# Kernel tuning notes

Measured on AMD Instinct MI355X. Metric: run time of the kernel, lower is better.

## Reference

```python
"""One inference step of a hybrid streaming encoder (Hymba-style parallel head groups).

Each layer: x -> RMSNorm(pre) -> ONE combined input projection whose columns are split into
  RG-LRU group  : x-path (D_RG) -> causal depthwise conv (width 4) -> RG-LRU scan;  SiLU gate path (D_RG)
  Conformer group: GLU value+gate (2*D_CV) -> causal depthwise conv (width 31) -> LayerNorm -> swish
                   -> pointwise projection;  SiLU gate path (D_CV)
-> concat of gated branch outputs (D_MIX) -> ONE output projection -> RMSNorm(post) -> residual add.
16 learned meta tokens are prepended to the new (prompt) streams and dropped from y_prompt.

Inputs:
  x_prompt       (BATCH, SEQ, D_MODEL)
  x_sample       (DEC_BATCH, DEC_SEQ, D_MODEL)
  state_rg_h     (DEPTH, DEC_BATCH, D_RG)              RG-LRU hidden state
  state_rg_conv  (DEPTH, DEC_BATCH, RG_CONV-1, D_RG)   last 3 inputs of the RG-LRU short conv
  state_cv_conv  (DEPTH, DEC_BATCH, CV_CONV-1, D_CV)   last 30 inputs of the Conformer depthwise conv
  weights (leading DEPTH axis except meta_tokens (N_META, D_MODEL)).
Outputs (tuple):
  y_prompt (BATCH, SEQ, D_MODEL), y_sample (DEC_BATCH, DEC_SEQ, D_MODEL),
  new_rg_h_prompt (DEPTH, BATCH, D_RG), new_rg_conv_prompt (DEPTH, BATCH, RG_CONV-1, D_RG),
  new_cv_conv_prompt (DEPTH, BATCH, CV_CONV-1, D_CV),
  new_rg_h_sample (DEPTH, DEC_BATCH, D_RG), new_rg_conv_sample (DEPTH, DEC_BATCH, RG_CONV-1, D_RG),
  new_cv_conv_sample (DEPTH, DEC_BATCH, CV_CONV-1, D_CV)
"""
import jax, jax.numpy as jnp
from jax import lax

D_MODEL = 1024
BATCH = 16
SEQ = 2048
DEPTH = 1
DEC_BATCH = 32
DEC_SEQ = 32

N_META = 16
D_RG = 1024
N_RG_HEADS = 16
RG_HEAD_DIM = D_RG // N_RG_HEADS
RG_CONV = 4
RG_C = 8.0
D_CV = 1024
CV_CONV = 31
D_MIX = D_RG + D_CV
D_IN = 2 * D_RG + 3 * D_CV
EPS = 1e-6


def rms_norm(x, g):
    xf = x.astype(jnp.float32)
    y = xf * lax.rsqrt(jnp.mean(xf * xf, axis=-1, keepdims=True) + EPS)
    return (y * g.astype(jnp.float32)).astype(x.dtype)


def layer_norm(x, g, b):
    xf = x.astype(jnp.float32)
    mu = jnp.mean(xf, axis=-1, keepdims=True)
    xc = xf - mu
    var = jnp.mean(xc * xc, axis=-1, keepdims=True)
    y = xc * lax.rsqrt(var + EPS) * g.astype(jnp.float32) + b.astype(jnp.float32)
    return y.astype(x.dtype)


def causal_dwconv(x, buf, w, b):
    width = w.shape[0]
    xp = jnp.concatenate([buf.astype(x.dtype), x], axis=1)
    y = lax.conv_general_dilated(
        xp, w[:, None, :].astype(x.dtype), window_strides=(1,), padding='VALID',
        dimension_numbers=('NWC', 'WIO', 'NWC'), feature_group_count=x.shape[-1])
    return y + b.astype(x.dtype), xp[:, xp.shape[1] - (width - 1):]


def rg_lru(x, h0, w_a, b_a, w_x, b_x, lam):
    bsz, t_len, _ = x.shape
    xf = x.astype(jnp.float32)
    xh = xf.reshape(bsz, t_len, N_RG_HEADS, RG_HEAD_DIM)
    r = jax.nn.sigmoid(jnp.einsum('bthi,hij->bthj', xh, w_a.astype(jnp.float32)).reshape(bsz, t_len, D_RG)
                       + b_a.astype(jnp.float32))
    i = jax.nn.sigmoid(jnp.einsum('bthi,hij->bthj', xh, w_x.astype(jnp.float32)).reshape(bsz, t_len, D_RG)
                       + b_x.astype(jnp.float32))
    log_a = -RG_C * r * jax.nn.softplus(-lam.astype(jnp.float32))
    a = jnp.exp(log_a)
    bx = jnp.sqrt(-jnp.expm1(2.0 * log_a)) * (i * xf)

    def step(h, ab):
        a_t, b_t = ab
        h = a_t * h + b_t
        return h, h

    h_last, hs = lax.scan(step, h0.astype(jnp.float32), (a.swapaxes(0, 1), bx.swapaxes(0, 1)))
    return hs.swapaxes(0, 1).astype(x.dtype), h_last.astype(h0.dtype)


def hybrid_layer(x, rg_buf, rg_h, cv_buf, pre_g, w_in, rg_cw, rg_cb, rg_wa, rg_ba, rg_wx, rg_bx, rg_lam,
                 cv_cw, cv_cb, cv_lg, cv_lb, cv_w2, cv_b2, w_out, post_g):
    xn = rms_norm(x, pre_g)
    u = jnp.einsum('btd,de->bte', xn, w_in.astype(x.dtype))
    xr, gr, cv_v, cv_g, gc = jnp.split(u, [D_RG, 2 * D_RG, 2 * D_RG + D_CV, 2 * D_RG + 2 * D_CV], axis=-1)
    xr, rg_buf_new = causal_dwconv(xr, rg_buf, rg_cw, rg_cb)
    hr, rg_h_new = rg_lru(xr, rg_h, rg_wa, rg_ba, rg_wx, rg_bx, rg_lam)
    y_r = hr * jax.nn.silu(gr)
    v = cv_v * jax.nn.sigmoid(cv_g)
    v, cv_buf_new = causal_dwconv(v, cv_buf, cv_cw, cv_cb)
    v = jax.nn.silu(layer_norm(v, cv_lg, cv_lb))
    y_c = (jnp.einsum('btc,ce->bte', v, cv_w2.astype(x.dtype)) + cv_b2.astype(x.dtype)) * jax.nn.silu(gc)
    y = jnp.einsum('btm,md->btd', jnp.concatenate([y_r, y_c], axis=-1), w_out.astype(x.dtype))
    return x + rms_norm(y, post_g), rg_buf_new, rg_h_new, cv_buf_new


def setup_inputs(seed: int = 0) -> dict:
    key = jax.random.key(seed)
    ks = jax.random.split(key, 24)
    f32 = jnp.float32
    nrm = lambda k, s, sc: jax.random.normal(k, s, f32) * sc
    u = jax.random.uniform(ks[12], (DEPTH, D_RG), f32, 0.9, 0.999)
    a0 = u ** (1.0 / RG_C)
    lam = jnp.log(a0) - jnp.log1p(-a0)
    return {
        'x_prompt': nrm(ks[0], (BATCH, SEQ, D_MODEL), 1.0),
        'x_sample': nrm(ks[1], (DEC_BATCH, DEC_SEQ, D_MODEL), 1.0),
        'state_rg_h': nrm(ks[2], (DEPTH, DEC_BATCH, D_RG), 0.5),
        'state_rg_conv': nrm(ks[3], (DEPTH, DEC_BATCH, RG_CONV - 1, D_RG), 1.0),
        'state_cv_conv': nrm(ks[4], (DEPTH, DEC_BATCH, CV_CONV - 1, D_CV), 0.5),
        'meta_tokens': nrm(ks[5], (N_META, D_MODEL), 1.0),
        'pre_norm_g': 1.0 + nrm(ks[6], (DEPTH, D_MODEL), 0.02),
        'w_in': nrm(ks[7], (DEPTH, D_MODEL, D_IN), D_MODEL ** -0.5),
        'rg_conv_w': nrm(ks[8], (DEPTH, RG_CONV, D_RG), RG_CONV ** -0.5),
        'rg_conv_b': nrm(ks[9], (DEPTH, D_RG), 0.02),
        'rg_wa': nrm(ks[10], (DEPTH, N_RG_HEADS, RG_HEAD_DIM, RG_HEAD_DIM), RG_HEAD_DIM ** -0.5),
        'rg_ba': nrm(ks[11], (DEPTH, D_RG), 0.02),
        'rg_wx': nrm(ks[13], (DEPTH, N_RG_HEADS, RG_HEAD_DIM, RG_HEAD_DIM), RG_HEAD_DIM ** -0.5),
        'rg_bx': nrm(ks[14], (DEPTH, D_RG), 0.02),
        'rg_lambda': lam,
        'cv_conv_w': nrm(ks[15], (DEPTH, CV_CONV, D_CV), CV_CONV ** -0.5),
        'cv_conv_b': nrm(ks[16], (DEPTH, D_CV), 0.02),
        'cv_ln_g': 1.0 + nrm(ks[17], (DEPTH, D_CV), 0.02),
        'cv_ln_b': nrm(ks[18], (DEPTH, D_CV), 0.02),
        'cv_w_pw2': nrm(ks[19], (DEPTH, D_CV, D_CV), D_CV ** -0.5),
        'cv_b_pw2': nrm(ks[20], (DEPTH, D_CV), 0.02),
        'w_out': nrm(ks[21], (DEPTH, D_MIX, D_MODEL), D_MIX ** -0.5),
        'post_norm_g': 1.0 + nrm(ks[22], (DEPTH, D_MODEL), 0.02),
    }


def reference(x_prompt, x_sample, state_rg_h, state_rg_conv, state_cv_conv, meta_tokens, pre_norm_g, w_in,
              rg_conv_w, rg_conv_b, rg_wa, rg_ba, rg_wx, rg_bx, rg_lambda, cv_conv_w, cv_conv_b, cv_ln_g,
              cv_ln_b, cv_w_pw2, cv_b_pw2, w_out, post_norm_g):
    bsz = x_prompt.shape[0]
    dt = x_prompt.dtype
    hp = jnp.concatenate([jnp.broadcast_to(meta_tokens.astype(dt)[None], (bsz, N_META, D_MODEL)), x_prompt], axis=1)
    hs = x_sample
    p_rgh, p_rgc, p_cvc, s_rgh, s_rgc, s_cvc = [], [], [], [], [], []
    for l in range(DEPTH):
        w = (pre_norm_g[l], w_in[l], rg_conv_w[l], rg_conv_b[l], rg_wa[l], rg_ba[l], rg_wx[l], rg_bx[l],
             rg_lambda[l], cv_conv_w[l], cv_conv_b[l], cv_ln_g[l], cv_ln_b[l], cv_w_pw2[l], cv_b_pw2[l],
             w_out[l], post_norm_g[l])
        hp, rgc, rgh, cvc = hybrid_layer(
            hp, jnp.zeros((bsz, RG_CONV - 1, D_RG), dt), jnp.zeros((bsz, D_RG), dt),
            jnp.zeros((bsz, CV_CONV - 1, D_CV), dt), *w)
        p_rgh.append(rgh); p_rgc.append(rgc); p_cvc.append(cvc)
        hs, rgc, rgh, cvc = hybrid_layer(hs, state_rg_conv[l], state_rg_h[l], state_cv_conv[l], *w)
        s_rgh.append(rgh); s_rgc.append(rgc); s_cvc.append(cvc)
    y_prompt = hp[:, N_META:]
    y_sample = hs
    return (y_prompt, y_sample, jnp.stack(p_rgh), jnp.stack(p_rgc), jnp.stack(p_cvc),
            jnp.stack(s_rgh), jnp.stack(s_rgc), jnp.stack(s_cvc))
```

## Files before the change

kernel.hip:

```cpp
#include <hip/hip_runtime.h>
#include <hip/hip_cooperative_groups.h>
#include <cstdio>
#include <cstdint>
namespace cg = cooperative_groups;
namespace pg8 {
#define PG8_LAS __attribute__((address_space(3)))
typedef unsigned short bf16_t;
typedef short bf16x8 __attribute__((ext_vector_type(8)));
typedef float f32x4 __attribute__((ext_vector_type(4)));
typedef unsigned u32x4 __attribute__((ext_vector_type(4)));
constexpr int BM = 256, BK = 64, HALF = 128, HTB = HALF * BK * 2  , STAGE_BYTES = 8 * HTB, NXCD = 8, WGM = 8;

__host__ __device__ __forceinline__ int lds_byte(int r, int c) { const int st = (r >> 4) * 2 + (c >> 5), rr = r & 15, cc = c & 31, ob = rr * 64 + cc * 2; return st * 1024 + (ob ^ (((ob >> 9) & 1) << 5)); }
__host__ __device__ __forceinline__ void stage_rc(int b, int& R, int& C) { const int st = b / 1024, sb = b % 1024, swz = sb ^ (((sb >> 9) & 1) << 5); R = (st >> 1) * 16 + swz / 64; C = (st & 1) * 32 + (swz % 64) / 2; }
__host__ __device__ __forceinline__ int perm32(int rho) { const int n = rho >> 4, i = rho & 15; return 8 * (i >> 2) + 4 * n + (i & 3); }

struct Unit { int pm, pn; };
struct Gemm { const bf16_t* A; const bf16_t* Bt; int M, N, K; };

struct StaticOrder {
    int nM, nN, nwg, G, c;
    __host__ __device__ void init(int M, int N, int G_, int c_) { nM = M / BM; nN = N / BM; nwg = nM * nN; G = G_; c = c_; }
    __host__ __device__ bool next(int i, Unit& u) const {
        const long L = (long)i * G + c; if (L >= nwg) return false;
        int wgid = (int)L; { const int q = nwg / NXCD, r = nwg % NXCD, xcd = wgid % NXCD, off = wgid / NXCD; wgid = (xcd < r ? xcd * (q + 1) : r * (q + 1) + (xcd - r) * q) + off; }
        const int nig = WGM * nN, gid = wgid / nig, fm = gid * WGM, gsz = (nM - fm) < WGM ? (nM - fm) : WGM;
        u.pm = fm + ((wgid % nig) % gsz); u.pn = (wgid % nig) / gsz; return true;
    }
    __device__ __forceinline__ void a_ready(const Unit&) const {}
    __device__ __forceinline__ void done(const Unit&) const {}
};

__device__ __forceinline__ unsigned cvt_pk_bf16(float lo, float hi) { unsigned r; asm volatile("v_cvt_pk_bf16_f32 %0, %1, %2" : "=v"(r) : "v"(lo), "v"(hi)); return r; }
template <class Epi, class Sched, bool ALIGN_EPI = false, bool SP2 = false>
__device__ __forceinline__ void gemm_phase(PG8_LAS unsigned char* lds, const Gemm g, const Sched& S, const Epi& E) {
    const int tid = threadIdx.x, wid = __builtin_amdgcn_readfirstlane(tid >> 6), lane = tid & 63, wr = wid >> 2, wc = wid & 3, fr = lane & 15, fq = lane >> 4;
    const int K = g.K, nt = K / BK;
    unsigned voffA[2], voffB[2];
#pragma unroll
    for (int i = 0; i < 2; ++i) { int R, C; stage_rc(tid * 16 + i * 8192, R, C); const int Rb = Epi::PERM ? ((R & ~31) + perm32(R & 31)) : R;
        voffA[i] = (unsigned)(R * K + C) * 2u; voffB[i] = (unsigned)(Rb * K + C) * 2u; }
    const size_t kstep = (size_t)(BK * 2);
    const size_t hstep = (size_t)HALF * K * 2;
    const size_t tstep = 2 * hstep;
    const unsigned ldsw = (unsigned)wid * 1024u;
    const int aoff = lds_byte(wr * 64 + fr, fq * 8), boff = lds_byte(wc * 32 + fr, fq * 8);
#define PG8_SA(b, h) (((b) * 2 + (h)) * HTB)
#define PG8_SB(b, h) ((4 + (b) * 2 + (h)) * HTB)
#define PG8_STAGE(bufoff, gbase, voff) do { _Pragma("unroll") for (int _i = 0; _i < 2; ++_i) \
        __builtin_amdgcn_global_load_lds((const unsigned*)((const char*)(gbase) + (voff)[_i]), (PG8_LAS unsigned*)(lds + (bufoff) + ldsw + _i * 8192), 16, 0, 0); } while (0)
#define PG8_LDA(dst, b, h) do { _Pragma("unroll") for (int m = 0; m < 4; ++m) _Pragma("unroll") for (int k = 0; k < 2; ++k) dst[m][k] = *(const PG8_LAS bf16x8*)(lds + PG8_SA(b, h) + aoff + m * 2048 + k * 1024); } while (0)
#define PG8_LDB(dst, b, h) do { _Pragma("unroll") for (int n = 0; n < 2; ++n) _Pragma("unroll") for (int k = 0; k < 2; ++k) dst[n][k] = *(const PG8_LAS bf16x8*)(lds + PG8_SB(b, h) + boff + n * 2048 + k * 1024); } while (0)
#define PG8_MMA(ai, bj, At, Bt) do { __builtin_amdgcn_s_setprio(1); _Pragma("unroll") for (int m = 0; m < 4; ++m) _Pragma("unroll") for (int n = 0; n < 2; ++n) _Pragma("unroll") for (int k = 0; k < 2; ++k) \
        acc[ai][bj][m][n] = __builtin_amdgcn_mfma_f32_16x16x32_bf16(Bt[n][k], At[m][k], acc[ai][bj][m][n], 0, 0, 0); __builtin_amdgcn_s_setprio(0); } while (0)
#define PG8_WAIT_V(n) asm volatile("s_waitcnt vmcnt(" #n ")" ::: "memory")
#define PG8_WAIT_L(n) asm volatile("s_waitcnt lgkmcnt(" #n ")" ::: "memory")
#define PG8_BAR __builtin_amdgcn_s_barrier()
#define PG8_SCHED __builtin_amdgcn_sched_barrier(0)
    Unit cur, nxt; int ui = 0;
    if (!S.next(0, cur)) return;
    f32x4 acc[2][2][4][2];
#pragma unroll
    for (int a = 0; a < 2; ++a)
#pragma unroll
        for (int b = 0; b < 2; ++b)
#pragma unroll
            for (int m = 0; m < 4; ++m)
#pragma unroll
                for (int n = 0; n < 2; ++n) acc[a][b][m][n] = (f32x4){0.f, 0.f, 0.f, 0.f};
    bf16x8 At[4][2], B0[2][2], B1[2][2];
    const char* cA = (const char*)g.A + (size_t)cur.pm * tstep; const char* cB = (const char*)g.Bt + (size_t)cur.pn * tstep;
    S.a_ready(cur);
    if constexpr (SP2) {
        PG8_STAGE(PG8_SB(0, 0), cB, voffB); PG8_STAGE(PG8_SB(0, 1), cB + hstep, voffB); PG8_STAGE(PG8_SA(0, 0), cA, voffA); PG8_STAGE(PG8_SA(0, 1), cA + hstep, voffA);
        if (wr == 1) PG8_BAR;
        PG8_WAIT_V(2); PG8_BAR;
        PG8_STAGE(PG8_SB(1, 0), cB + kstep, voffB); PG8_STAGE(PG8_SA(1, 0), cA + kstep, voffA); PG8_STAGE(PG8_SB(1, 1), cB + hstep + kstep, voffB);
        PG8_WAIT_V(6); PG8_BAR;
    } else {
        PG8_STAGE(PG8_SB(0, 0), cB, voffB); PG8_STAGE(PG8_SA(0, 0), cA, voffA); PG8_STAGE(PG8_SB(0, 1), cB + hstep, voffB); PG8_STAGE(PG8_SA(0, 1), cA + hstep, voffA);
        if (wr == 1) PG8_BAR;
        PG8_WAIT_V(4); PG8_BAR;
        PG8_STAGE(PG8_SB(1, 0), cB + kstep, voffB); PG8_STAGE(PG8_SA(1, 0), cA + kstep, voffA); PG8_STAGE(PG8_SB(1, 1), cB + hstep + kstep, voffB);
        PG8_WAIT_V(6); PG8_BAR;
    }
    for (;;) {
        const bool has_next = S.next(ui + 1, nxt);
        const char* nA = has_next ? (const char*)g.A + (size_t)nxt.pm * tstep : cA; const char* nB = has_next ? (const char*)g.Bt + (size_t)nxt.pn * tstep : cB;
        for (int t = 0; t < nt; t += 2) {
            const bool last = (t == nt - 2);
            const char* a1 = cA + (size_t)(t + 1) * kstep;
            const char* a2 = last ? nA : cA + (size_t)(t + 2) * kstep; const char* b2 = last ? nB : cB + (size_t)(t + 2) * kstep;
            const char* a3 = a2 + kstep; const char* b3 = b2 + kstep;
            if (last && has_next) S.a_ready(nxt);
            if constexpr (SP2) {
            PG8_LDB(B0, 0, 0); PG8_LDB(B1, 0, 1); PG8_SCHED; PG8_LDA(At, 0, 0); PG8_STAGE(PG8_SA(1, 1), a1 + hstep, voffA);
            PG8_WAIT_V(8); PG8_WAIT_L(0); PG8_BAR; PG8_MMA(0, 0, At, B0); PG8_MMA(0, 1, At, B1); PG8_BAR; PG8_SCHED;
            PG8_LDA(At, 0, 1); PG8_STAGE(PG8_SB(0, 0), b2, voffB); PG8_STAGE(PG8_SB(0, 1), b2 + hstep, voffB); PG8_STAGE(PG8_SA(0, 0), a2, voffA);
            PG8_WAIT_V(8); PG8_WAIT_L(0); PG8_BAR; PG8_MMA(1, 0, At, B0); PG8_MMA(1, 1, At, B1); PG8_BAR; PG8_SCHED;
            PG8_LDB(B0, 1, 0); PG8_LDB(B1, 1, 1); PG8_SCHED; PG8_LDA(At, 1, 0); PG8_STAGE(PG8_SA(0, 1), a2 + hstep, voffA);
            PG8_WAIT_V(8); PG8_WAIT_L(0); PG8_BAR; PG8_MMA(0, 0, At, B0); PG8_MMA(0, 1, At, B1); PG8_BAR; PG8_SCHED;
            PG8_LDA(At, 1, 1); PG8_STAGE(PG8_SB(1, 0), b3, voffB); PG8_STAGE(PG8_SB(1, 1), b3 + hstep, voffB); PG8_STAGE(PG8_SA(1, 0), a3, voffA);
            PG8_WAIT_V(8); PG8_WAIT_L(0); PG8_BAR; PG8_MMA(1, 0, At, B0); PG8_MMA(1, 1, At, B1); PG8_BAR; PG8_SCHED;
            } else {
            PG8_LDB(B0, 0, 0); PG8_SCHED; PG8_LDA(At, 0, 0); PG8_STAGE(PG8_SA(1, 1), a1 + hstep, voffA);
            PG8_WAIT_L(8); PG8_BAR; PG8_WAIT_L(0); PG8_MMA(0, 0, At, B0); PG8_BAR; PG8_SCHED;
            PG8_LDB(B1, 0, 1); PG8_STAGE(PG8_SB(0, 0), b2, voffB);
            PG8_BAR; PG8_WAIT_L(0); PG8_MMA(0, 1, At, B1); PG8_BAR;
            PG8_LDA(At, 0, 1); PG8_STAGE(PG8_SA(0, 0), a2, voffA);
            PG8_BAR; PG8_WAIT_L(0); PG8_MMA(1, 0, At, B0); PG8_BAR; PG8_SCHED;
            PG8_STAGE(PG8_SB(0, 1), b2 + hstep, voffB);
            PG8_WAIT_V(6); PG8_BAR; PG8_MMA(1, 1, At, B1); PG8_BAR;
            PG8_LDB(B0, 1, 0); PG8_SCHED; PG8_LDA(At, 1, 0); PG8_STAGE(PG8_SA(0, 1), a2 + hstep, voffA);
            PG8_WAIT_L(8); PG8_BAR; PG8_WAIT_L(0); PG8_MMA(0, 0, At, B0); PG8_BAR; PG8_SCHED;
            PG8_LDB(B1, 1, 1); PG8_STAGE(PG8_SB(1, 0), b3, voffB);
            PG8_BAR; PG8_WAIT_L(0); PG8_MMA(0, 1, At, B1); PG8_BAR;
            PG8_LDA(At, 1, 1); PG8_STAGE(PG8_SA(1, 0), a3, voffA);
            PG8_BAR; PG8_WAIT_L(0); PG8_MMA(1, 0, At, B0); PG8_BAR; PG8_SCHED;
            PG8_STAGE(PG8_SB(1, 1), b3 + hstep, voffB);
            PG8_WAIT_V(6); PG8_BAR; PG8_MMA(1, 1, At, B1); PG8_BAR;
            }
        }
        if constexpr (ALIGN_EPI) { if (wr == 0) PG8_BAR; }
        if constexpr (!Epi::AFTER_DRAIN) { E(acc, cur, wr, wc, fr, fq); S.done(cur); }
        if (!has_next) break;
#pragma unroll
        for (int a = 0; a < 2; ++a)
#pragma unroll
            for (int b = 0; b < 2; ++b)
#pragma unroll
                for (int m = 0; m < 4; ++m)
#pragma unroll
                    for (int n = 0; n < 2; ++n) acc[a][b][m][n] = (f32x4){0.f, 0.f, 0.f, 0.f};
        cur = nxt; cA = nA; cB = nB; ++ui;
        if constexpr (ALIGN_EPI) { if (wr == 1) PG8_BAR; }
    }
    PG8_WAIT_V(0);
    if constexpr (!ALIGN_EPI) { if (wr == 0) PG8_BAR; }
    PG8_BAR;
    if constexpr (Epi::AFTER_DRAIN) { E.fused(acc, cur, wr, wc, fr, fq, lds, wid, lane); S.done(cur); }
#undef PG8_SA
#undef PG8_SB
#undef PG8_STAGE
#undef PG8_LDA
#undef PG8_LDB
#undef PG8_MMA
#undef PG8_WAIT_V
#undef PG8_WAIT_L
#undef PG8_BAR
#undef PG8_SCHED
}
}

#ifndef PG8_SP2
#define PG8_SP2 true
#endif
#ifndef PG8_ALIGN
#define PG8_ALIGN true
#endif

constexpr int DM = 1024, NB = 16, SEQ = 2048, NMETA = 16, TP = SEQ + NMETA;
constexpr int DB = 32, DS = 32;
constexpr int MP = NB * TP, MS = DB * DS, M = MP + MS;
constexpr int DIN = 5120, DMIX = 2048;
constexpr int NSEQ = NB + DB;
constexpr float EPS = 1e-6f;
static_assert(M % 256 == 0, "M tiles");

constexpr size_t MiB = 1u << 20;
constexpr size_t ACT = (size_t)M * 1024 * 2;
constexpr size_t WS_WIN = 1 * MiB, WS_W2 = 11 * MiB, WS_WOUT = 13 * MiB;
constexpr size_t WS_XN = 20 * MiB;
constexpr size_t WS_XR = WS_XN + ACT, WS_GR = WS_XR + ACT, WS_V = WS_GR + ACT, WS_GC = WS_V + ACT, WS_YCAT = WS_GC + ACT;
constexpr size_t WS_END = WS_YCAT + 2 * ACT;
constexpr size_t WS_Y = WS_XR;

constexpr size_t O_YP = 0, O_YS = (size_t)NB * SEQ * DM, O_RGH_P = O_YS + (size_t)MS * DM, O_RGC_P = O_RGH_P + NB * 1024,
                 O_CVC_P = O_RGC_P + NB * 3 * 1024, O_RGH_S = O_CVC_P + NB * 30 * 1024, O_RGC_S = O_RGH_S + DB * 1024,
                 O_CVC_S = O_RGC_S + DB * 3 * 1024, O_END = O_CVC_S + DB * 30 * 1024;

constexpr int LDS_BYTES = 147456;

#define GAS __attribute__((address_space(1)))
#define LAS __attribute__((address_space(3)))
typedef unsigned short bf16;
typedef unsigned v4u __attribute__((ext_vector_type(4)));
typedef unsigned v2u __attribute__((ext_vector_type(2)));
typedef float f32x4 __attribute__((ext_vector_type(4)));
typedef float f32x2 __attribute__((ext_vector_type(2)));
typedef short bf16x8 __attribute__((ext_vector_type(8)));
#define LDS_WAIT() asm volatile("s_waitcnt lgkmcnt(0)" ::: "memory")

__device__ __forceinline__ unsigned pk2(float lo, float hi) { return pg8::cvt_pk_bf16(lo, hi); }
__device__ __forceinline__ float bflo(unsigned u) { return __builtin_bit_cast(float, u << 16); }
__device__ __forceinline__ float bfhi(unsigned u) { return __builtin_bit_cast(float, u & 0xffff0000u); }
__device__ __forceinline__ float fsigmoid(float x) { return __builtin_amdgcn_rcpf(1.0f + __builtin_amdgcn_exp2f(-1.4426950408889634f * x)); }
__device__ __forceinline__ float fsilu(float x) { return x * fsigmoid(x); }
__device__ __forceinline__ float wave_sum(float v) {
#pragma unroll
    for (int o = 1; o < 64; o <<= 1) v += __shfl_xor(v, o);
    return v;
}

struct Args { const float* in[23]; float* out; unsigned char* ws; int ph_lo, ph_hi; };

struct Epi1 {
    static constexpr bool PERM = true, AFTER_DRAIN = false;
    bf16 *XR, *GR, *V, *GC;
    __device__ __forceinline__ void operator()(const pg8::f32x4 (&acc)[2][2][4][2], const pg8::Unit& u, int wr, int wc, int fr, int fq) const {
        const int row0 = u.pm * 256 + wr * 64 + fr; const int pn = u.pn;
        if (pn >= 8 && pn < 16) {
            const int col0 = 128 * (pn - 8) + wc * 32 + 8 * fq;
#pragma unroll
            for (int ai = 0; ai < 2; ++ai)
#pragma unroll
                for (int m = 0; m < 4; ++m) {
                    float o[8];
#pragma unroll
                    for (int n = 0; n < 2; ++n)
#pragma unroll
                        for (int e = 0; e < 4; ++e) o[4 * n + e] = acc[ai][0][m][n][e] * fsigmoid(acc[ai][1][m][n][e]);
                    v4u w; w.x = pk2(o[0], o[1]); w.y = pk2(o[2], o[3]); w.z = pk2(o[4], o[5]); w.w = pk2(o[6], o[7]);
                    *(v4u*)(V + (size_t)(row0 + ai * 128 + m * 16) * 1024 + col0) = w;
                }
        } else {
            bf16* base; int colt; bool act;
            if (pn < 4) { base = XR; colt = pn * 256; act = false; }
            else if (pn < 8) { base = GR; colt = (pn - 4) * 256; act = true; }
            else { base = GC; colt = (pn - 16) * 256; act = true; }
            const int col0 = colt + wc * 32 + 8 * fq;
#pragma unroll
            for (int ai = 0; ai < 2; ++ai)
#pragma unroll
                for (int m = 0; m < 4; ++m) {
                    bf16* rowp = base + (size_t)(row0 + ai * 128 + m * 16) * 1024 + col0;
#pragma unroll
                    for (int bj = 0; bj < 2; ++bj) {
                        float o[8];
#pragma unroll
                        for (int n = 0; n < 2; ++n)
#pragma unroll
                            for (int e = 0; e < 4; ++e) { const float x = acc[ai][bj][m][n][e]; o[4 * n + e] = act ? fsilu(x) : x; }
                        v4u w; w.x = pk2(o[0], o[1]); w.y = pk2(o[2], o[3]); w.z = pk2(o[4], o[5]); w.w = pk2(o[6], o[7]);
                        *(v4u*)(rowp + bj * 128) = w;
                    }
                }
        }
    }
};
struct Epi2 {
    static constexpr bool PERM = true, AFTER_DRAIN = false;
    bf16* YCAT; const bf16* GC; const float* bias;
    __device__ __forceinline__ void operator()(const pg8::f32x4 (&acc)[2][2][4][2], const pg8::Unit& u, int wr, int wc, int fr, int fq) const {
        const int row0 = u.pm * 256 + wr * 64 + fr, col0 = u.pn * 256 + wc * 32 + 8 * fq;
        f32x4 bv[2][2];
#pragma unroll
        for (int bj = 0; bj < 2; ++bj)
#pragma unroll
            for (int n = 0; n < 2; ++n) bv[bj][n] = *(const f32x4*)(bias + col0 + bj * 128 + 4 * n);
#pragma unroll
        for (int ai = 0; ai < 2; ++ai)
#pragma unroll
            for (int m = 0; m < 4; ++m) {
                const size_t r = (size_t)(row0 + ai * 128 + m * 16);
#pragma unroll
                for (int bj = 0; bj < 2; ++bj) {
                    const v4u g = *(const v4u*)(GC + r * 1024 + col0 + bj * 128);
                    const f32x4 v0 = acc[ai][bj][m][0] + bv[bj][0], v1 = acc[ai][bj][m][1] + bv[bj][1];
                    v4u w; w.x = pk2(v0[0] * bflo(g.x), v0[1] * bfhi(g.x)); w.y = pk2(v0[2] * bflo(g.y), v0[3] * bfhi(g.y));
                    w.z = pk2(v1[0] * bflo(g.z), v1[1] * bfhi(g.z)); w.w = pk2(v1[2] * bflo(g.w), v1[3] * bfhi(g.w));
                    *(v4u*)(YCAT + r * 2048 + 1024 + col0 + bj * 128) = w;
                }
            }
    }
};
struct Epi3 {
    static constexpr bool PERM = false, AFTER_DRAIN = false;
    float* C;
    __device__ __forceinline__ void operator()(const pg8::f32x4 (&acc)[2][2][4][2], const pg8::Unit& u, int wr, int wc, int fr, int fq) const {
        const int row0 = u.pm * 256 + wr * 64 + fr, col0 = u.pn * 256 + wc * 32 + 4 * fq;
#pragma unroll
        for (int ai = 0; ai < 2; ++ai)
#pragma unroll
            for (int m = 0; m < 4; ++m) { float* rowp = C + (size_t)(row0 + ai * 128 + m * 16) * 1024 + col0;
#pragma unroll
                for (int bj = 0; bj < 2; ++bj)
#pragma unroll
                    for (int n = 0; n < 2; ++n) *(f32x4*)(rowp + bj * 128 + n * 16) = acc[ai][bj][m][n]; }
    }
};

constexpr size_t CTL_CNT = 0, CTL_SLOTS = 65536;
struct OrderP4 {
    int nwg, G, c;
    __device__ void init(int M_, int G_, int c_) { nwg = (M_ / 256) * 4; G = G_; c = c_; }
    __device__ bool next(int i, pg8::Unit& u) const { const int L = i * G + c; if (L >= nwg) return false; u.pm = L >> 2; u.pn = L & 3; return true; }
    __device__ __forceinline__ void a_ready(const pg8::Unit&) const {}
    __device__ __forceinline__ void done(const pg8::Unit&) const {}
};
struct EpiFinal {
    static constexpr bool PERM = false, AFTER_DRAIN = false;
    const float* xp; const float* xs; float* out; const float* g; float* slots; unsigned* cnt; LAS float* scr;
    __device__ __forceinline__ void operator()(const pg8::f32x4 (&acc)[2][2][4][2], const pg8::Unit& u, int wr, int wc, int fr, int fq) const {
        const int tid = threadIdx.x, lane = tid & 63, wid = __builtin_amdgcn_readfirstlane(tid >> 6);
        LAS float* P = scr; LAS float* S = scr + 1024;
#pragma unroll
        for (int ai = 0; ai < 2; ++ai)
#pragma unroll
            for (int m = 0; m < 4; ++m) {
                float s = 0.f;
#pragma unroll
                for (int bj = 0; bj < 2; ++bj)
#pragma unroll
                    for (int n = 0; n < 2; ++n) { const pg8::f32x4 x = acc[ai][bj][m][n]; s += (x[0] * x[0] + x[1] * x[1]) + (x[2] * x[2] + x[3] * x[3]); }
                s += __shfl_xor(s, 16); s += __shfl_xor(s, 32);
                if (fq == 0) P[(ai * 128 + wr * 64 + m * 16 + fr) * 4 + wc] = s;
            }
        asm volatile("s_waitcnt lgkmcnt(0)" ::: "memory"); __builtin_amdgcn_s_barrier(); asm volatile("" ::: "memory");
        if (tid < 256) { const f32x4 p = *(const LAS f32x4*)(P + tid * 4);
            __hip_atomic_store(slots + ((size_t)(u.pm * 256 + tid) * 4 + u.pn), (p.x + p.y) + (p.z + p.w), __ATOMIC_RELAXED, __HIP_MEMORY_SCOPE_AGENT); }
        asm volatile("s_waitcnt vmcnt(0)" ::: "memory");
        if (wid < 4 && lane == 0) __hip_atomic_fetch_add(cnt + 64 * u.pm, 1u, __ATOMIC_RELAXED, __HIP_MEMORY_SCOPE_AGENT);
        if (wid == 0) {
            unsigned spins = 0;
            while ((unsigned)__builtin_amdgcn_readfirstlane(__hip_atomic_load(cnt + 64 * u.pm, __ATOMIC_RELAXED, __HIP_MEMORY_SCOPE_AGENT)) < 16u) { __builtin_amdgcn_s_sleep(2); if (++spins > (1u << 22)) break; }
            __builtin_amdgcn_fence(__ATOMIC_ACQUIRE, "agent");
        }
        asm volatile("s_waitcnt vmcnt(0) lgkmcnt(0)" ::: "memory"); __builtin_amdgcn_s_barrier(); asm volatile("" ::: "memory");
        if (tid < 256) { const float* sl = slots + (size_t)(u.pm * 256 + tid) * 4; float t = 0.f;
#pragma unroll
            for (int q = 0; q < 4; ++q) t += __hip_atomic_load(sl + q, __ATOMIC_RELAXED, __HIP_MEMORY_SCOPE_AGENT);
            S[tid] = 1.0f / sqrtf(t * (1.f / 1024.f) + EPS); }
        asm volatile("s_waitcnt lgkmcnt(0)" ::: "memory"); __builtin_amdgcn_s_barrier(); asm volatile("" ::: "memory");
        const int col0 = u.pn * 256 + wc * 32 + 4 * fq;
        f32x4 gv[2][2];
#pragma unroll
        for (int bj = 0; bj < 2; ++bj)
#pragma unroll
            for (int n = 0; n < 2; ++n) gv[bj][n] = *(const f32x4*)(g + col0 + bj * 128 + n * 16);
#pragma unroll
        for (int ai = 0; ai < 2; ++ai)
#pragma unroll
            for (int m = 0; m < 4; ++m) {
                const int rl = ai * 128 + wr * 64 + m * 16 + fr, r = u.pm * 256 + rl; const float rs = S[rl];
                const float* xrow; float* orow; bool ok = true;
                if (r < MP) { const int b = r / TP, t = r - b * TP; ok = t >= NMETA; const size_t o = ((size_t)b * SEQ + (ok ? t - NMETA : 0)) * DM; xrow = xp + o; orow = out + O_YP + o; }
                else { const size_t o = (size_t)(r - MP) * DM; xrow = xs + o; orow = out + O_YS + o; }
                if (ok) {
#pragma unroll
                    for (int bj = 0; bj < 2; ++bj)
#pragma unroll
                        for (int n = 0; n < 2; ++n) { const f32x4 xv = *(const f32x4*)(xrow + col0 + bj * 128 + n * 16);
                            *(f32x4*)(orow + col0 + bj * 128 + n * 16) = xv + acc[ai][bj][m][n] * rs * gv[bj][n]; }
                }
                asm volatile("" ::: "memory");
            }
    }
};

__device__ __forceinline__ void p0_transpose_item(const float* W, int K, int N, bf16* WT, int k0, int n0, int dst_row0, LAS float* scr, int lane) {
#pragma unroll 8
    for (int i = 0; i < 32; ++i) { const int kk = 2 * i + (lane >> 5); scr[kk * 33 + (lane & 31)] = W[(size_t)(k0 + kk) * N + n0 + (lane & 31)]; }
    LDS_WAIT();
    const int c = lane & 7;
#pragma unroll
    for (int j = 0; j < 4; ++j) { const int n = (lane >> 3) + 8 * j; const LAS float* s = scr + (8 * c) * 33 + n;
        v4u o; o.x = pk2(s[0 * 33], s[1 * 33]); o.y = pk2(s[2 * 33], s[3 * 33]); o.z = pk2(s[4 * 33], s[5 * 33]); o.w = pk2(s[6 * 33], s[7 * 33]);
        *(v4u*)(WT + (size_t)(dst_row0 + n) * K + k0 + 8 * c) = o; }
    LDS_WAIT();
}
__device__ __forceinline__ int win_dst_row(int n) {
    if (n < 2048 || n >= 4096) return n;
    if (n < 3072) { const int c = n - 2048; return 2048 + 256 * (c >> 7) + (c & 127); }
    const int c = n - 3072; return 2048 + 256 * (c >> 7) + 128 + (c & 127);
}
__device__ __forceinline__ const float* x_row_ptr(const float* xp, const float* xs, const float* meta, int r) {
    if (r < MP) { const int b = r / TP, t = r - b * TP; return t < NMETA ? meta + (size_t)t * DM : xp + ((size_t)b * SEQ + (t - NMETA)) * DM; }
    return xs + (size_t)(r - MP) * DM;
}
__device__ __forceinline__ void p0_prologue(const Args& a, LAS unsigned char* lds, int gw, int NGW, int wave, int lane) {
    LAS float* scr = (LAS float*)(lds + wave * 16384);
    constexpr int I_IN = 16 * 160, I_W2 = 16 * 32, I_WO = 32 * 32;
    bf16* WinT = (bf16*)(a.ws + WS_WIN); bf16* W2T = (bf16*)(a.ws + WS_W2); bf16* WoT = (bf16*)(a.ws + WS_WOUT);
    for (int it = gw; it < I_IN + I_W2 + I_WO; it += NGW) {
        int r = it;
        if (r < I_IN) { const int kb = r / 160, nb = r % 160; p0_transpose_item(a.in[7], 1024, DIN, WinT, 64 * kb, 32 * nb, win_dst_row(32 * nb), scr, lane); continue; } r -= I_IN;
        if (r < I_W2) { const int kb = r / 32, nb = r % 32; p0_transpose_item(a.in[19], 1024, 1024, W2T, 64 * kb, 32 * nb, 32 * nb, scr, lane); continue; } r -= I_W2;
        { const int kb = r / 32, nb = r % 32; p0_transpose_item(a.in[21], 2048, 1024, WoT, 64 * kb, 32 * nb, 32 * nb, scr, lane); }
    }
    if (gw < 133) { if (lane == 0) *((unsigned*)(a.ws + CTL_CNT) + 64 * gw) = 0u; }
    bf16* XN = (bf16*)(a.ws + WS_XN);
    const f32x4* gp = (const f32x4*)a.in[6] + lane;
    f32x4 g[4];
#pragma unroll
    for (int j = 0; j < 4; ++j) g[j] = gp[64 * j];
    for (int r = gw; r < M; r += NGW) {
        const f32x4* xr = (const f32x4*)x_row_ptr(a.in[0], a.in[1], a.in[5], r) + lane;
        f32x4 v[4]; float s = 0.f;
#pragma unroll
        for (int j = 0; j < 4; ++j) { v[j] = xr[64 * j]; s += (v[j].x * v[j].x + v[j].y * v[j].y) + (v[j].z * v[j].z + v[j].w * v[j].w); }
        const float rstd = 1.0f / sqrtf(wave_sum(s) * (1.f / DM) + EPS);
        v2u* o8 = (v2u*)(XN + (size_t)r * DM) + lane;
#pragma unroll
        for (int j = 0; j < 4; ++j) { v2u o; o.x = pk2(v[j].x * rstd * g[j].x, v[j].y * rstd * g[j].y); o.y = pk2(v[j].z * rstd * g[j].z, v[j].w * rstd * g[j].w); o8[64 * j] = o; }
    }
}

constexpr int RG_XS = 0, RG_GS = 18944, RG_XC = 37376, RG_YS = 72192, RG_TOT = 90624, RG_CW = 98816, RG_BF = 100096;
constexpr int XS_STRIDE = 144, XC_STRIDE = 68;

__device__ __forceinline__ void rg_prefetch(v4u (&px)[3], v4u (&pg)[2], const bf16* XR, const bf16* GR, const float* rgbuf, int row0, int T, int h, int c0, int tid) {
#pragma unroll
    for (int j = 0; j < 3; ++j) {
        const int idx = tid + 512 * j, row = idx >> 3, seg = idx & 7, t = c0 - 3 + row;
        v4u v = (v4u){0u, 0u, 0u, 0u};
        if (row < 131) {
            if (t >= 0 && t < T) v = *(const v4u*)(XR + (size_t)(row0 + t) * 1024 + h * 64 + seg * 8);
            else if (t < 0 && rgbuf) { const f32x4* p = (const f32x4*)(rgbuf + (3 + t) * 1024 + h * 64 + seg * 8); const f32x4 a = p[0], b = p[1];
                v.x = pk2(a.x, a.y); v.y = pk2(a.z, a.w); v.z = pk2(b.x, b.y); v.w = pk2(b.z, b.w); }
        }
        px[j] = v;
    }
#pragma unroll
    for (int j = 0; j < 2; ++j) {
        const int idx = tid + 512 * j, row = idx >> 3, seg = idx & 7, t = c0 + row;
        v4u v = (v4u){0u, 0u, 0u, 0u};
        if (t < T) v = *(const v4u*)(GR + (size_t)(row0 + t) * 1024 + h * 64 + seg * 8);
        pg[j] = v;
    }
}

__device__ __forceinline__ void rg_item(const Args& a, LAS unsigned char* lds, int s, int h) {
    const int tid = threadIdx.x, lane = tid & 63, w = __builtin_amdgcn_readfirstlane(tid >> 6), fr = lane & 15, fq = lane >> 4;
    const bf16* XR = (const bf16*)(a.ws + WS_XR); const bf16* GR = (const bf16*)(a.ws + WS_GR); bf16* YCAT = (bf16*)(a.ws + WS_YCAT);
    int row0, T; const float* h0 = nullptr; const float* rgbuf = nullptr; float* hout;
    if (s < NB) { row0 = s * TP; T = TP; hout = a.out + O_RGH_P + (size_t)s * 1024; }
    else { const int q = s - NB; row0 = MP + q * DS; T = DS; h0 = a.in[2] + (size_t)q * 1024; rgbuf = a.in[3] + (size_t)q * 3 * 1024; hout = a.out + O_RGH_S + (size_t)q * 1024; }
    const int nch = (T + 127) >> 7;
    LAS float* cwl = (LAS float*)(lds + RG_CW);
    if (tid < 320) { const int k = tid >> 6, c = tid & 63; cwl[tid] = (k < 4) ? a.in[8][k * 1024 + h * 64 + c] : a.in[9][h * 64 + c]; }
    {
        const int mat = tid >> 8, i4 = tid & 255, k = i4 >> 2, nt = i4 & 3, ks = k >> 5, fqk = (k & 31) >> 3, e = k & 7;
        const float* wsrc = (mat ? a.in[12] : a.in[10]) + (size_t)h * 4096 + k * 64 + nt * 16;
        LAS unsigned short* dst = (LAS unsigned short*)(lds + RG_BF + ((mat * 8 + nt * 2 + ks) * 64 + fqk * 16) * 16 + e * 2);
#pragma unroll
        for (int q = 0; q < 4; ++q) { const f32x4 v = ((const f32x4*)wsrc)[q];
            dst[(4 * q + 0) * 8] = (unsigned short)(pk2(v.x, 0.f) & 0xffffu); dst[(4 * q + 1) * 8] = (unsigned short)(pk2(v.y, 0.f) & 0xffffu);
            dst[(4 * q + 2) * 8] = (unsigned short)(pk2(v.z, 0.f) & 0xffffu); dst[(4 * q + 3) * 8] = (unsigned short)(pk2(v.w, 0.f) & 0xffffu); }
    }
    float ba_[4], bx_[4], nsp[4], hc[4];
#pragma unroll
    for (int nt = 0; nt < 4; ++nt) { const int c = h * 64 + 16 * nt + fr; ba_[nt] = a.in[11][c]; bx_[nt] = a.in[13][c];
        const float x = -a.in[14][c]; const float sp = fmaxf(x, 0.f) + log1pf(expf(-fabsf(x)));
        nsp[nt] = -8.0f * sp * 1.4426950408889634f; hc[nt] = h0 ? h0[c] : 0.f; }

    v4u px[3], pg[2];
    rg_prefetch(px, pg, XR, GR, rgbuf, row0, T, h, 0, tid);
    LAS float* xcw = (LAS float*)(lds + RG_XC + w * (16 * XC_STRIDE * 4));
    LAS unsigned char* ysw = lds + RG_YS + w * (16 * XS_STRIDE);
    for (int ch = 0; ch < nch; ++ch) {
        const int c0 = ch * 128, par = ch & 1;
#pragma unroll
        for (int j = 0; j < 3; ++j) { const int idx = tid + 512 * j, row = idx >> 3, seg = idx & 7; if (row < 131) *(LAS v4u*)(lds + RG_XS + row * XS_STRIDE + seg * 16) = px[j]; }
#pragma unroll
        for (int j = 0; j < 2; ++j) { const int idx = tid + 512 * j, row = idx >> 3, seg = idx & 7; *(LAS v4u*)(lds + RG_GS + row * XS_STRIDE + seg * 16) = pg[j]; }
        __syncthreads();
        if (ch + 1 < nch) rg_prefetch(px, pg, XR, GR, rgbuf, row0, T, h, c0 + 128, tid);
        bf16x8 Af[2];
#pragma unroll
        for (int ks = 0; ks < 2; ++ks) {
            const int cb = 32 * ks + 8 * fq;
            f32x4 lo = *(const LAS f32x4*)(cwl + 256 + cb), hi = *(const LAS f32x4*)(cwl + 256 + cb + 4);
#pragma unroll
            for (int k = 0; k < 4; ++k) {
                const v4u xv = *(const LAS v4u*)(lds + RG_XS + (16 * w + fr + k) * XS_STRIDE + cb * 2);
                const f32x4 wl = *(const LAS f32x4*)(cwl + 64 * k + cb), wh = *(const LAS f32x4*)(cwl + 64 * k + cb + 4);
                lo.x += wl.x * bflo(xv.x); lo.y += wl.y * bfhi(xv.x); lo.z += wl.z * bflo(xv.y); lo.w += wl.w * bfhi(xv.y);
                hi.x += wh.x * bflo(xv.z); hi.y += wh.y * bfhi(xv.z); hi.z += wh.z * bflo(xv.w); hi.w += wh.w * bfhi(xv.w);
            }
            v4u u; u.x = pk2(lo.x, lo.y); u.y = pk2(lo.z, lo.w); u.z = pk2(hi.x, hi.y); u.w = pk2(hi.z, hi.w);
            Af[ks] = __builtin_bit_cast(bf16x8, u);
            *(LAS f32x4*)(xcw + fr * XC_STRIDE + cb) = lo; *(LAS f32x4*)(xcw + fr * XC_STRIDE + cb + 4) = hi;
        }
        f32x4 accA[4], accX[4];
#pragma unroll
        for (int nt = 0; nt < 4; ++nt) { accA[nt] = (f32x4){0.f, 0.f, 0.f, 0.f}; accX[nt] = (f32x4){0.f, 0.f, 0.f, 0.f};
#pragma unroll
            for (int ks = 0; ks < 2; ++ks) { const bf16x8 Ba = *(const LAS bf16x8*)(lds + RG_BF + ((nt * 2 + ks) * 64 + lane) * 16), Bx = *(const LAS bf16x8*)(lds + RG_BF + ((8 + nt * 2 + ks) * 64 + lane) * 16);
                                             accA[nt] = __builtin_amdgcn_mfma_f32_16x16x32_bf16(Af[ks], Ba, accA[nt], 0, 0, 0);
                                             accX[nt] = __builtin_amdgcn_mfma_f32_16x16x32_bf16(Af[ks], Bx, accX[nt], 0, 0, 0); } }
        LDS_WAIT();
        float hl[4][4], pl[4][4], sg[4][4], PE[4], HE[4];
#pragma unroll
        for (int nt = 0; nt < 4; ++nt) {
            float P = 1.f, H = 0.f;
#pragma unroll
            for (int j = 0; j < 4; ++j) {
                const int row = 4 * fq + j, cc = 16 * nt + fr;
                const float xc = xcw[row * XC_STRIDE + cc];
                const unsigned short gsv = *(const LAS unsigned short*)(lds + RG_GS + (16 * w + row) * XS_STRIDE + cc * 2);
                sg[nt][j] = __builtin_bit_cast(float, (unsigned)gsv << 16);
                const float r = fsigmoid(accA[nt][j] + ba_[nt]), ig = fsigmoid(accX[nt][j] + bx_[nt]);
                float av = __builtin_amdgcn_exp2f(r * nsp[nt]);
                float bv = __builtin_amdgcn_sqrtf(fmaxf(fmaf(-av, av, 1.0f), 0.f)) * (ig * xc);
                if (c0 + 16 * w + row >= T) { av = 1.f; bv = 0.f; }
                H = fmaf(av, H, bv); P *= av; hl[nt][j] = H; pl[nt][j] = P;
            }
            float Pi = P, Hi = H;
            { const float tp = __shfl_up(Pi, 16), th = __shfl_up(Hi, 16); if (fq >= 1) { Hi = fmaf(Pi, th, Hi); Pi *= tp; } }
            { const float tp = __shfl_up(Pi, 32), th = __shfl_up(Hi, 32); if (fq >= 2) { Hi = fmaf(Pi, th, Hi); Pi *= tp; } }
            { const float tp = __shfl_up(Pi, 16), th = __shfl_up(Hi, 16); PE[nt] = fq >= 1 ? tp : 1.f; HE[nt] = fq >= 1 ? th : 0.f; }
            if (fq == 3) *(LAS f32x2*)(lds + RG_TOT + ((par * 8 + w) * 64 + 16 * nt + fr) * 8) = (f32x2){Pi, Hi};
        }
        __syncthreads();
#pragma unroll
        for (int nt = 0; nt < 4; ++nt) {
            float run = hc[nt], cin = 0.f;
#pragma unroll
            for (int ww = 0; ww < 8; ++ww) { const f32x2 t = *(const LAS f32x2*)(lds + RG_TOT + ((par * 8 + ww) * 64 + 16 * nt + fr) * 8);
                if (ww == w) cin = run; run = fmaf(t.x, run, t.y); }
            hc[nt] = run;
            const float G = fmaf(PE[nt], cin, HE[nt]);
#pragma unroll
            for (int j = 0; j < 4; ++j) { const float hv = fmaf(pl[nt][j], G, hl[nt][j]); const float y = hv * sg[nt][j];
                *(LAS unsigned short*)(ysw + (4 * fq + j) * XS_STRIDE + (16 * nt + fr) * 2) = (unsigned short)(pk2(y, 0.f) & 0xffffu); }
        }
        LDS_WAIT();
        { const int row = lane >> 2, q = lane & 3, t = c0 + 16 * w + row;
          const v4u y0 = *(const LAS v4u*)(ysw + row * XS_STRIDE + q * 32), y1 = *(const LAS v4u*)(ysw + row * XS_STRIDE + q * 32 + 16);
          if (t < T) { bf16* dst = YCAT + (size_t)(row0 + t) * 2048 + h * 64 + q * 16; *(v4u*)dst = y0; *(v4u*)(dst + 8) = y1; } }
    }
    if (w == 0 && fq == 0) {
#pragma unroll
        for (int nt = 0; nt < 4; ++nt) hout[h * 64 + 16 * nt + fr] = hc[nt];
    }
    __syncthreads();
}

__device__ __forceinline__ void cv_item(const Args& a, LAS unsigned char* lds, int s, int t0, const f32x2 (&cw)[31], f32x2 cb) {
    const int tid = threadIdx.x, lane = tid & 63, w = __builtin_amdgcn_readfirstlane(tid >> 6);
    const bf16* V = (const bf16*)(a.ws + WS_V); bf16* VN = (bf16*)(a.ws + WS_XN);
    int row0; const float* cvbuf = nullptr;
    if (s < NB) row0 = s * TP; else { const int q = s - NB; row0 = MP + q * DS; cvbuf = a.in[4] + (size_t)q * 30 * 1024; }
    unsigned vin[46];
#pragma unroll
    for (int i = 0; i < 46; ++i) {
        const int j = t0 + i;
        if (j < 30) { if (cvbuf) { const f32x2 f = *(const f32x2*)(cvbuf + j * 1024 + 2 * tid); vin[i] = pk2(f.x, f.y); } else vin[i] = 0u; }
        else vin[i] = *(const unsigned*)(V + (size_t)(row0 + j - 30) * 1024 + 2 * tid);
    }
    f32x2 o[16];
#pragma unroll
    for (int k = 0; k < 16; ++k) o[k] = cb;
#pragma unroll
    for (int i = 0; i < 46; ++i) {
        const f32x2 x = (f32x2){bflo(vin[i]), bfhi(vin[i])};
#pragma unroll
        for (int k = 0; k < 16; ++k) { const int tap = i - k; if (tap >= 0 && tap <= 30) o[k] = cw[tap] * x + o[k]; }
    }
    LAS float* cbuf = (LAS float*)lds;
#pragma unroll
    for (int k = 0; k < 16; ++k) *(LAS f32x2*)(cbuf + k * 1024 + 2 * tid) = o[k];
    __syncthreads();
#pragma unroll
    for (int rr = 0; rr < 2; ++rr) {
        const int row = 2 * w + rr;
        f32x4 v[4]; float sum = 0.f;
#pragma unroll
        for (int j = 0; j < 4; ++j) { v[j] = *(const LAS f32x4*)(cbuf + row * 1024 + 4 * lane + 256 * j); sum += (v[j].x + v[j].y) + (v[j].z + v[j].w); }
        const float mean = wave_sum(sum) * (1.f / 1024.f); float q = 0.f;
#pragma unroll
        for (int j = 0; j < 4; ++j) { v[j] = v[j] - mean; q += (v[j].x * v[j].x + v[j].y * v[j].y) + (v[j].z * v[j].z + v[j].w * v[j].w); }
        const float rstd = 1.0f / sqrtf(wave_sum(q) * (1.f / 1024.f) + EPS);
        v2u* dst = (v2u*)(VN + (size_t)(row0 + t0 + row) * 1024) + lane;
#pragma unroll
        for (int j = 0; j < 4; ++j) {
            const f32x4 g = *((const f32x4*)a.in[17] + lane + 64 * j), b = *((const f32x4*)a.in[18] + lane + 64 * j);
            const f32x4 y = v[j] * rstd * g + b;
            v2u ov; ov.x = pk2(fsilu(y.x), fsilu(y.y)); ov.y = pk2(fsilu(y.z), fsilu(y.w)); dst[64 * j] = ov;
        }
    }
    __syncthreads();
}

__global__ void __launch_bounds__(512, 2) hymba_fwd(Args args) {
    extern __shared__ __attribute__((aligned(16))) unsigned char lds_raw[];
    cg::grid_group grid = cg::this_grid();
    LAS unsigned char* lds = (LAS unsigned char*)lds_raw;
    const int tid = threadIdx.x, lane = tid & 63, wave = __builtin_amdgcn_readfirstlane(tid >> 6);
    const int G = gridDim.x, bx = blockIdx.x;
    const int vcu = (G % 8 == 0) ? (bx % 8) * (G / 8) + bx / 8 : bx;
    const int gw = vcu * 8 + wave, NGW = G * 8;
    const int lo = args.ph_lo, hi = args.ph_hi;
#define IN(k) (lo <= (k) && (k) < hi)
#define BOTH(k) (IN(k) && IN((k) + 1))
    unsigned char* ws = args.ws;

    if (IN(0)) { p0_prologue(args, lds, gw, NGW, wave, lane); if (BOTH(0)) grid.sync(); }

    if (IN(1)) {
        pg8::Gemm g{(const bf16*)(ws + WS_XN), (const bf16*)(ws + WS_WIN), M, DIN, 1024}; pg8::StaticOrder S; S.init(M, DIN, G, bx);
        Epi1 E{(bf16*)(ws + WS_XR), (bf16*)(ws + WS_GR), (bf16*)(ws + WS_V), (bf16*)(ws + WS_GC)};
        pg8::gemm_phase<Epi1, pg8::StaticOrder, PG8_ALIGN, PG8_SP2>(lds, g, S, E);
        if (BOTH(1)) grid.sync();
    }

    if (IN(2)) {
        __syncthreads();
        for (int it = bx; it < NB * 16; it += G) rg_item(args, lds, it >> 4, it & 15);
        {
            f32x2 cw[31];
#pragma unroll
            for (int k = 0; k < 31; ++k) cw[k] = *(const f32x2*)(args.in[15] + k * 1024 + 2 * tid);
            const f32x2 cb = *(const f32x2*)(args.in[16] + 2 * tid);
            constexpr int NCV_P = NB * (TP / 16), NCV = NCV_P + DB * (DS / 16);
            for (int it = bx; it < NCV; it += G) {
                int s, t0;
                if (it < NCV_P) { s = it / (TP / 16); t0 = (it - s * (TP / 16)) * 16; } else { const int r = it - NCV_P; s = NB + (r >> 1); t0 = (r & 1) * 16; }
                cv_item(args, lds, s, t0, cw, cb);
            }
        }
        for (int it = bx; it < DB * 16; it += G) rg_item(args, lds, NB + (it >> 4), it & 15);
        {
            const bf16* XR = (const bf16*)(ws + WS_XR); const bf16* V = (const bf16*)(ws + WS_V);
            const int gt = vcu * 512 + tid, NGT = G * 512;
            for (int i = gt; i < NSEQ * 33 * 512; i += NGT) {
                const int c2 = i & 511, rr = (i >> 9) % 33, s = (i >> 9) / 33;
                int row0, T; float* o3; float* o30;
                if (s < NB) { row0 = s * TP; T = TP; o3 = args.out + O_RGC_P + (size_t)s * 3 * 1024; o30 = args.out + O_CVC_P + (size_t)s * 30 * 1024; }
                else { const int q = s - NB; row0 = MP + q * DS; T = DS; o3 = args.out + O_RGC_S + (size_t)q * 3 * 1024; o30 = args.out + O_CVC_S + (size_t)q * 30 * 1024; }
                if (rr < 3) { const unsigned u = *(const unsigned*)(XR + (size_t)(row0 + T - 3 + rr) * 1024 + 2 * c2); *(f32x2*)(o3 + rr * 1024 + 2 * c2) = (f32x2){bflo(u), bfhi(u)}; }
                else { const int r2 = rr - 3; const unsigned u = *(const unsigned*)(V + (size_t)(row0 + T - 30 + r2) * 1024 + 2 * c2); *(f32x2*)(o30 + r2 * 1024 + 2 * c2) = (f32x2){bflo(u), bfhi(u)}; }
            }
        }
        if (BOTH(2)) grid.sync();
    }

    if (IN(3)) {
        pg8::Gemm g{(const bf16*)(ws + WS_XN), (const bf16*)(ws + WS_W2), M, 1024, 1024}; pg8::StaticOrder S; S.init(M, 1024, G, bx);
        Epi2 E{(bf16*)(ws + WS_YCAT), (const bf16*)(ws + WS_GC), args.in[20]};
        pg8::gemm_phase<Epi2, pg8::StaticOrder, PG8_ALIGN, PG8_SP2>(lds, g, S, E);
        if (BOTH(3)) grid.sync();
    }

    if (IN(4)) {
        pg8::Gemm g{(const bf16*)(ws + WS_YCAT), (const bf16*)(ws + WS_WOUT), M, 1024, 2048}; OrderP4 S; S.init(M, G, vcu);
        EpiFinal E{args.in[0], args.in[1], args.out, args.in[22], (float*)(ws + CTL_SLOTS), (unsigned*)(ws + CTL_CNT), (LAS float*)(lds + 131072)};
        pg8::gemm_phase<EpiFinal, OrderP4, true, PG8_SP2>(lds, g, S, E);
    }
#undef IN
#undef BOTH
}

extern "C" void kernel_launch(void* const* d_in, const int* in_sizes, int n_in, void* d_out, int out_size, void* d_ws, size_t ws_size, hipStream_t stream) {
    static int grid = 0;
    if (grid == 0) {
        if (n_in != 23 || out_size != (int)O_END || ws_size < WS_END) { fprintf(stderr, "kernel_launch: unexpected problem (n_in %d, out %d, ws %zu; need ws >= %zu)\n", n_in, out_size, ws_size, (size_t)WS_END); grid = -1; return; }
        int dev = 0, cus = 0, per_cu = 0;
        if (hipGetDevice(&dev) != hipSuccess || hipDeviceGetAttribute(&cus, hipDeviceAttributeMultiprocessorCount, dev) != hipSuccess) { grid = -1; return; }
        if (hipFuncSetAttribute((const void*)hymba_fwd, hipFuncAttributeMaxDynamicSharedMemorySize, LDS_BYTES) != hipSuccess) { fprintf(stderr, "kernel_launch: hipFuncSetAttribute failed\n"); grid = -1; return; }
        if (hipOccupancyMaxActiveBlocksPerMultiprocessor(&per_cu, (const void*)hymba_fwd, 512, LDS_BYTES) != hipSuccess || per_cu < 1) { fprintf(stderr, "kernel_launch: occupancy query says %d\n", per_cu); per_cu = 1; }
        (void)hipGetLastError();
        grid = cus - (cus % 8);
    }
    if (grid < 0) return;
    Args a{};
    for (int i = 0; i < 23; ++i) a.in[i] = (const float*)d_in[i];
    a.out = (float*)d_out; a.ws = (unsigned char*)d_ws;
    void* kargs[] = {&a};
#ifdef PROBE_DBL
    const int cuts[4] = {0, PROBE_DBL + 1, PROBE_DBL + 1, 5}; const int los[3] = {0, PROBE_DBL, PROBE_DBL + 1};
    for (int li = 0; li < 3; ++li) { a.ph_lo = los[li]; a.ph_hi = cuts[li + 1]; if (a.ph_lo >= a.ph_hi) continue;
        hipError_t e = hipLaunchCooperativeKernel((const void*)hymba_fwd, dim3(grid), dim3(512), kargs, LDS_BYTES, stream);
        if (e != hipSuccess) fprintf(stderr, "kernel_launch: cooperative launch failed: %s (grid %d)\n", hipGetErrorString(e), grid); }
#else
    a.ph_lo = 0; a.ph_hi = 5;
    hipError_t e = hipLaunchCooperativeKernel((const void*)hymba_fwd, dim3(grid), dim3(512), kargs, LDS_BYTES, stream);
    if (e != hipSuccess) fprintf(stderr, "kernel_launch: cooperative launch failed: %s (grid %d)\n", hipGetErrorString(e), grid);
#endif
}
```

Baseline: 989.8 us.

## Replace grid.sync with XCD-hierarchical barrier and restructure RG-LRU/conv phase

Swaps the cooperative grid.sync between phases for a custom two-level barrier that first counts arrivals per XCD and then across XCDs, with spin timeouts. A hipMemset of the control area is added before each launch. The RG-LRU scan stage is now double-buffered in LDS. Its B-fragment weights and softplus constants are precomputed once in the prologue instead of per item. Decode streams are packed four per item, and the conformer conv is rewritten to work on larger sliding-window units with LayerNorm params staged in LDS. The changes target barrier cost and redundant per-item setup, but they add complexity, an extra memset launch and a risk of deadlock or timeout in the custom barrier.

```diff
diff --git a/kernel.hip b/kernel.hip
--- a/kernel.hip
+++ b/kernel.hip
@@ -190,6 +190,7 @@
 typedef float f32x2 __attribute__((ext_vector_type(2)));
 typedef short bf16x8 __attribute__((ext_vector_type(8)));
 #define LDS_WAIT() asm volatile("s_waitcnt lgkmcnt(0)" ::: "memory")
+__device__ __forceinline__ void lds_barrier() { asm volatile("s_waitcnt lgkmcnt(0)\n\ts_barrier" ::: "memory"); }
 
 __device__ __forceinline__ unsigned pk2(float lo, float hi) { return pg8::cvt_pk_bf16(lo, hi); }
 __device__ __forceinline__ float bflo(unsigned u) { return __builtin_bit_cast(float, u << 16); }
@@ -202,7 +203,7 @@
     return v;
 }
 
-struct Args { const float* in[23]; float* out; unsigned char* ws; int ph_lo, ph_hi; };
+struct Args { const float* in[23]; float* out; unsigned char* ws; int ph_lo, ph_hi, p2mask, pad; };
 
 struct Epi1 {
     static constexpr bool PERM = true, AFTER_DRAIN = false;
@@ -290,7 +291,7 @@
     }
 };
 
-constexpr size_t CTL_CNT = 0, CTL_SLOTS = 65536;
+constexpr size_t CTL_CNT = 0, CTL_SLOTS = 65536, CTL_BF = 655360, CTL_NSP = 917504;
 struct OrderP4 {
     int nwg, G, c;
     __device__ void init(int M_, int G_, int c_) { nwg = (M_ / 256) * 4; G = G_; c = c_; }
@@ -389,6 +390,16 @@
         { const int kb = r / 32, nb = r % 32; p0_transpose_item(a.in[21], 2048, 1024, WoT, 64 * kb, 32 * nb, 32 * nb, scr, lane); }
     }
     if (gw < 133) { if (lane == 0) *((unsigned*)(a.ws + CTL_CNT) + 64 * gw) = 0u; }
+    {
+        bf16* BF = (bf16*)(a.ws + CTL_BF); float* NSP = (float*)(a.ws + CTL_NSP);
+        for (int i = gw * 64 + lane; i < 2 * 16 * 4096; i += NGW * 64) {
+            const int mat = i >> 16, r = i & 65535, h = r >> 12, k = (r >> 6) & 63, n = r & 63;
+            const float v = (mat ? a.in[12] : a.in[10])[r];
+            const int f = mat * 8 + (n >> 4) * 2 + (k >> 5), ln = ((k & 31) >> 3) * 16 + (n & 15), e = k & 7;
+            BF[((size_t)(h * 16 + f) * 64 + ln) * 8 + e] = (bf16)(pk2(v, 0.f) & 0xffffu);
+        }
+        for (int c = gw * 64 + lane; c < 1024; c += NGW * 64) { const float x = -a.in[14][c]; const float sp = fmaxf(x, 0.f) + log1pf(expf(-fabsf(x))); NSP[c] = -8.0f * sp * 1.4426950408889634f; }
+    }
     bf16* XN = (bf16*)(a.ws + WS_XN);
     const f32x4* gp = (const f32x4*)a.in[6] + lane;
     f32x4 g[4];
@@ -406,66 +417,69 @@
     }
 }
 
-constexpr int RG_XS = 0, RG_GS = 18944, RG_XC = 37376, RG_YS = 72192, RG_TOT = 90624, RG_CW = 98816, RG_BF = 100096;
+constexpr int RG_XS0 = 0, RG_XS_SZ = 20160, RG_GS0 = 40320, RG_GS_SZ = 18432, RG_XC = 77184, RG_TOT = 112000, RG_CW = 120192, RG_BF = 121472;
 constexpr int XS_STRIDE = 144, XC_STRIDE = 68;
 
+template <bool PACKED>
 __device__ __forceinline__ void rg_prefetch(v4u (&px)[3], v4u (&pg)[2], const bf16* XR, const bf16* GR, const float* rgbuf, int row0, int T, int h, int c0, int tid) {
 #pragma unroll
     for (int j = 0; j < 3; ++j) {
-        const int idx = tid + 512 * j, row = idx >> 3, seg = idx & 7, t = c0 - 3 + row;
-        v4u v = (v4u){0u, 0u, 0u, 0u};
-        if (row < 131) {
-            if (t >= 0 && t < T) v = *(const v4u*)(XR + (size_t)(row0 + t) * 1024 + h * 64 + seg * 8);
-            else if (t < 0 && rgbuf) { const f32x4* p = (const f32x4*)(rgbuf + (3 + t) * 1024 + h * 64 + seg * 8); const f32x4 a = p[0], b = p[1];
-                v.x = pk2(a.x, a.y); v.y = pk2(a.z, a.w); v.z = pk2(b.x, b.y); v.w = pk2(b.z, b.w); }
-        }
-        px[j] = v;
+        const int idx = tid + 512 * j, row = idx >> 3, seg = idx & 7;
+        int t;
+        if (PACKED) { const int rc = row < 140 ? row : 139; const int q = rc / 35; t = 32 * q + (rc - 35 * q - 3 >= 0 ? rc - 35 * q - 3 : 0); }
+        else { t = c0 - 3 + row; t = t < 0 ? 0 : (t > T - 1 ? T - 1 : t); }
+        px[j] = *(const v4u*)(XR + (size_t)(row0 + t) * 1024 + h * 64 + seg * 8);
     }
 #pragma unroll
     for (int j = 0; j < 2; ++j) {
-        const int idx = tid + 512 * j, row = idx >> 3, seg = idx & 7, t = c0 + row;
-        v4u v = (v4u){0u, 0u, 0u, 0u};
-        if (t < T) v = *(const v4u*)(GR + (size_t)(row0 + t) * 1024 + h * 64 + seg * 8);
-        pg[j] = v;
-    }
-}
-
-__device__ __forceinline__ void rg_item(const Args& a, LAS unsigned char* lds, int s, int h) {
+        const int idx = tid + 512 * j, row = idx >> 3, seg = idx & 7; int t = c0 + row; t = t > T - 1 ? T - 1 : t;
+        pg[j] = *(const v4u*)(GR + (size_t)(row0 + t) * 1024 + h * 64 + seg * 8);
+    }
+}
+template <bool PACKED>
+__device__ __forceinline__ void rg_stage(LAS unsigned char* lds, int buf, const v4u (&px)[3], const v4u (&pg)[2], const float* rgbuf, int T, int h, int c0, int tid) {
+    const v4u z = (v4u){0u, 0u, 0u, 0u};
+#pragma unroll
+    for (int j = 0; j < 3; ++j) { const int idx = tid + 512 * j, row = idx >> 3, seg = idx & 7;
+        v4u v = px[j];
+        if (PACKED) {
+            if (row < 140) { const int q = row / 35, t = row - 35 * q - 3;
+                if (t < 0) { const f32x4* p = (const f32x4*)(rgbuf + (size_t)q * 3072 + (3 + t) * 1024 + h * 64 + seg * 8); const f32x4 a = p[0], b = p[1];
+                    v.x = pk2(a.x, a.y); v.y = pk2(a.z, a.w); v.z = pk2(b.x, b.y); v.w = pk2(b.z, b.w); } }
+        } else { const int t = c0 - 3 + row; v = (t >= 0 && t < T) ? v : z; }
+        if (row < 140) *(LAS v4u*)(lds + RG_XS0 + buf * RG_XS_SZ + row * XS_STRIDE + seg * 16) = v; }
+#pragma unroll
+    for (int j = 0; j < 2; ++j) { const int idx = tid + 512 * j, row = idx >> 3, seg = idx & 7; const v4u v = (c0 + row < T) ? pg[j] : z;
+        *(LAS v4u*)(lds + RG_GS0 + buf * RG_GS_SZ + row * XS_STRIDE + seg * 16) = v; }
+}
+
+template <bool PACKED>
+__device__ __forceinline__ void rg_item(const Args& a, LAS unsigned char* lds, int sq, int h) {
     const int tid = threadIdx.x, lane = tid & 63, w = __builtin_amdgcn_readfirstlane(tid >> 6), fr = lane & 15, fq = lane >> 4;
     const bf16* XR = (const bf16*)(a.ws + WS_XR); const bf16* GR = (const bf16*)(a.ws + WS_GR); bf16* YCAT = (bf16*)(a.ws + WS_YCAT);
-    int row0, T; const float* h0 = nullptr; const float* rgbuf = nullptr; float* hout;
-    if (s < NB) { row0 = s * TP; T = TP; hout = a.out + O_RGH_P + (size_t)s * 1024; }
-    else { const int q = s - NB; row0 = MP + q * DS; T = DS; h0 = a.in[2] + (size_t)q * 1024; rgbuf = a.in[3] + (size_t)q * 3 * 1024; hout = a.out + O_RGH_S + (size_t)q * 1024; }
-    const int nch = (T + 127) >> 7;
+    const int row0 = PACKED ? MP + 128 * sq : sq * TP, T = PACKED ? 128 : TP, nch = PACKED ? 1 : (TP + 127) / 128;
+    const float* rgbuf = PACKED ? a.in[3] + (size_t)(4 * sq) * 3072 : nullptr;
     LAS float* cwl = (LAS float*)(lds + RG_CW);
     if (tid < 320) { const int k = tid >> 6, c = tid & 63; cwl[tid] = (k < 4) ? a.in[8][k * 1024 + h * 64 + c] : a.in[9][h * 64 + c]; }
-    {
-        const int mat = tid >> 8, i4 = tid & 255, k = i4 >> 2, nt = i4 & 3, ks = k >> 5, fqk = (k & 31) >> 3, e = k & 7;
-        const float* wsrc = (mat ? a.in[12] : a.in[10]) + (size_t)h * 4096 + k * 64 + nt * 16;
-        LAS unsigned short* dst = (LAS unsigned short*)(lds + RG_BF + ((mat * 8 + nt * 2 + ks) * 64 + fqk * 16) * 16 + e * 2);
-#pragma unroll
-        for (int q = 0; q < 4; ++q) { const f32x4 v = ((const f32x4*)wsrc)[q];
-            dst[(4 * q + 0) * 8] = (unsigned short)(pk2(v.x, 0.f) & 0xffffu); dst[(4 * q + 1) * 8] = (unsigned short)(pk2(v.y, 0.f) & 0xffffu);
-            dst[(4 * q + 2) * 8] = (unsigned short)(pk2(v.z, 0.f) & 0xffffu); dst[(4 * q + 3) * 8] = (unsigned short)(pk2(v.w, 0.f) & 0xffffu); }
-    }
+    { const v4u* src = (const v4u*)(a.ws + CTL_BF + (size_t)h * 16384) + tid * 2; LAS v4u* dst = (LAS v4u*)(lds + RG_BF) + tid * 2; dst[0] = src[0]; dst[1] = src[1]; }
     float ba_[4], bx_[4], nsp[4], hc[4];
 #pragma unroll
-    for (int nt = 0; nt < 4; ++nt) { const int c = h * 64 + 16 * nt + fr; ba_[nt] = a.in[11][c]; bx_[nt] = a.in[13][c];
-        const float x = -a.in[14][c]; const float sp = fmaxf(x, 0.f) + log1pf(expf(-fabsf(x)));
-        nsp[nt] = -8.0f * sp * 1.4426950408889634f; hc[nt] = h0 ? h0[c] : 0.f; }
+    for (int nt = 0; nt < 4; ++nt) { const int c = h * 64 + 16 * nt + fr; ba_[nt] = a.in[11][c]; bx_[nt] = a.in[13][c]; nsp[nt] = ((const float*)(a.ws + CTL_NSP))[c];
+        hc[nt] = PACKED ? a.in[2][(size_t)(4 * sq + (w >> 1)) * 1024 + c] : 0.f; }
+    const int xrow_base = PACKED ? 35 * (w >> 1) + 16 * (w & 1) : 16 * w;
 
     v4u px[3], pg[2];
-    rg_prefetch(px, pg, XR, GR, rgbuf, row0, T, h, 0, tid);
+    rg_prefetch<PACKED>(px, pg, XR, GR, rgbuf, row0, T, h, 0, tid);
+    rg_stage<PACKED>(lds, 0, px, pg, rgbuf, T, h, 0, tid);
+    if (nch > 1) rg_prefetch<PACKED>(px, pg, XR, GR, rgbuf, row0, T, h, 128, tid);
+    lds_barrier();
     LAS float* xcw = (LAS float*)(lds + RG_XC + w * (16 * XC_STRIDE * 4));
-    LAS unsigned char* ysw = lds + RG_YS + w * (16 * XS_STRIDE);
+    LAS unsigned char* ysw = (LAS unsigned char*)xcw;
     for (int ch = 0; ch < nch; ++ch) {
-        const int c0 = ch * 128, par = ch & 1;
-#pragma unroll
-        for (int j = 0; j < 3; ++j) { const int idx = tid + 512 * j, row = idx >> 3, seg = idx & 7; if (row < 131) *(LAS v4u*)(lds + RG_XS + row * XS_STRIDE + seg * 16) = px[j]; }
-#pragma unroll
-        for (int j = 0; j < 2; ++j) { const int idx = tid + 512 * j, row = idx >> 3, seg = idx & 7; *(LAS v4u*)(lds + RG_GS + row * XS_STRIDE + seg * 16) = pg[j]; }
-        __syncthreads();
-        if (ch + 1 < nch) rg_prefetch(px, pg, XR, GR, rgbuf, row0, T, h, c0 + 128, tid);
+        const int c0 = ch * 128, buf = ch & 1;
+        if (ch + 1 < nch) { rg_stage<PACKED>(lds, buf ^ 1, px, pg, rgbuf, T, h, c0 + 128, tid); if (ch + 2 < nch) rg_prefetch<PACKED>(px, pg, XR, GR, rgbuf, row0, T, h, c0 + 256, tid); }
+        const LAS unsigned char* xs = lds + RG_XS0 + buf * RG_XS_SZ; const LAS unsigned char* gs = lds + RG_GS0 + buf * RG_GS_SZ;
+        if (a.p2mask & 32) { lds_barrier(); continue; }
         bf16x8 Af[2];
 #pragma unroll
         for (int ks = 0; ks < 2; ++ks) {
@@ -473,7 +487,7 @@
             f32x4 lo = *(const LAS f32x4*)(cwl + 256 + cb), hi = *(const LAS f32x4*)(cwl + 256 + cb + 4);
 #pragma unroll
             for (int k = 0; k < 4; ++k) {
-                const v4u xv = *(const LAS v4u*)(lds + RG_XS + (16 * w + fr + k) * XS_STRIDE + cb * 2);
+                const v4u xv = *(const LAS v4u*)(xs + (xrow_base + fr + k) * XS_STRIDE + cb * 2);
                 const f32x4 wl = *(const LAS f32x4*)(cwl + 64 * k + cb), wh = *(const LAS f32x4*)(cwl + 64 * k + cb + 4);
                 lo.x += wl.x * bflo(xv.x); lo.y += wl.y * bfhi(xv.x); lo.z += wl.z * bflo(xv.y); lo.w += wl.w * bfhi(xv.y);
                 hi.x += wh.x * bflo(xv.z); hi.y += wh.y * bfhi(xv.z); hi.z += wh.z * bflo(xv.w); hi.w += wh.w * bfhi(xv.w);
@@ -498,86 +512,185 @@
             for (int j = 0; j < 4; ++j) {
                 const int row = 4 * fq + j, cc = 16 * nt + fr;
                 const float xc = xcw[row * XC_STRIDE + cc];
-                const unsigned short gsv = *(const LAS unsigned short*)(lds + RG_GS + (16 * w + row) * XS_STRIDE + cc * 2);
+                const unsigned short gsv = *(const LAS unsigned short*)(gs + (16 * w + row) * XS_STRIDE + cc * 2);
                 sg[nt][j] = __builtin_bit_cast(float, (unsigned)gsv << 16);
                 const float r = fsigmoid(accA[nt][j] + ba_[nt]), ig = fsigmoid(accX[nt][j] + bx_[nt]);
                 float av = __builtin_amdgcn_exp2f(r * nsp[nt]);
                 float bv = __builtin_amdgcn_sqrtf(fmaxf(fmaf(-av, av, 1.0f), 0.f)) * (ig * xc);
-                if (c0 + 16 * w + row >= T) { av = 1.f; bv = 0.f; }
+                if (!PACKED && c0 + 16 * w + row >= T) { av = 1.f; bv = 0.f; }
                 H = fmaf(av, H, bv); P *= av; hl[nt][j] = H; pl[nt][j] = P;
             }
             float Pi = P, Hi = H;
             { const float tp = __shfl_up(Pi, 16), th = __shfl_up(Hi, 16); if (fq >= 1) { Hi = fmaf(Pi, th, Hi); Pi *= tp; } }
             { const float tp = __shfl_up(Pi, 32), th = __shfl_up(Hi, 32); if (fq >= 2) { Hi = fmaf(Pi, th, Hi); Pi *= tp; } }
             { const float tp = __shfl_up(Pi, 16), th = __shfl_up(Hi, 16); PE[nt] = fq >= 1 ? tp : 1.f; HE[nt] = fq >= 1 ? th : 0.f; }
-            if (fq == 3) *(LAS f32x2*)(lds + RG_TOT + ((par * 8 + w) * 64 + 16 * nt + fr) * 8) = (f32x2){Pi, Hi};
-        }
-        __syncthreads();
+            if (fq == 3) *(LAS f32x2*)(lds + RG_TOT + ((buf * 8 + w) * 64 + 16 * nt + fr) * 8) = (f32x2){Pi, Hi};
+        }
+        lds_barrier();
 #pragma unroll
         for (int nt = 0; nt < 4; ++nt) {
-            float run = hc[nt], cin = 0.f;
-#pragma unroll
-            for (int ww = 0; ww < 8; ++ww) { const f32x2 t = *(const LAS f32x2*)(lds + RG_TOT + ((par * 8 + ww) * 64 + 16 * nt + fr) * 8);
-                if (ww == w) cin = run; run = fmaf(t.x, run, t.y); }
-            hc[nt] = run;
-            const float G = fmaf(PE[nt], cin, HE[nt]);
-#pragma unroll
-            for (int j = 0; j < 4; ++j) { const float hv = fmaf(pl[nt][j], G, hl[nt][j]); const float y = hv * sg[nt][j];
+            float cin;
+            if (PACKED) {
+                const f32x2 tp = *(const LAS f32x2*)(lds + RG_TOT + ((buf * 8 + (w & 6)) * 64 + 16 * nt + fr) * 8);
+                const f32x2 tq = *(const LAS f32x2*)(lds + RG_TOT + ((buf * 8 + (w | 1)) * 64 + 16 * nt + fr) * 8);
+                const float mid = fmaf(tp.x, hc[nt], tp.y);
+                cin = (w & 1) ? mid : hc[nt];
+                hc[nt] = fmaf(tq.x, mid, tq.y);
+            } else {
+                float run = hc[nt]; cin = 0.f;
+#pragma unroll
+                for (int ww = 0; ww < 8; ++ww) { const f32x2 t = *(const LAS f32x2*)(lds + RG_TOT + ((buf * 8 + ww) * 64 + 16 * nt + fr) * 8);
+                    if (ww == w) cin = run; run = fmaf(t.x, run, t.y); }
+                hc[nt] = run;
+            }
+            const float Gc = fmaf(PE[nt], cin, HE[nt]);
+#pragma unroll
+            for (int j = 0; j < 4; ++j) { const float hv = fmaf(pl[nt][j], Gc, hl[nt][j]); const float y = hv * sg[nt][j];
                 *(LAS unsigned short*)(ysw + (4 * fq + j) * XS_STRIDE + (16 * nt + fr) * 2) = (unsigned short)(pk2(y, 0.f) & 0xffffu); }
         }
         LDS_WAIT();
         { const int row = lane >> 2, q = lane & 3, t = c0 + 16 * w + row;
           const v4u y0 = *(const LAS v4u*)(ysw + row * XS_STRIDE + q * 32), y1 = *(const LAS v4u*)(ysw + row * XS_STRIDE + q * 32 + 16);
-          if (t < T) { bf16* dst = YCAT + (size_t)(row0 + t) * 2048 + h * 64 + q * 16; *(v4u*)dst = y0; *(v4u*)(dst + 8) = y1; } }
-    }
-    if (w == 0 && fq == 0) {
-#pragma unroll
-        for (int nt = 0; nt < 4; ++nt) hout[h * 64 + 16 * nt + fr] = hc[nt];
-    }
-    __syncthreads();
-}
-
-__device__ __forceinline__ void cv_item(const Args& a, LAS unsigned char* lds, int s, int t0, const f32x2 (&cw)[31], f32x2 cb) {
+          if (t < T && !(a.p2mask & 16)) { bf16* dst = YCAT + (size_t)(row0 + t) * 2048 + h * 64 + q * 16; *(v4u*)dst = y0; *(v4u*)(dst + 8) = y1; } }
+        LDS_WAIT();
+    }
+    if (PACKED) { if ((w & 1) && fq == 0) {
+#pragma unroll
+        for (int nt = 0; nt < 4; ++nt) a.out[O_RGH_S + (size_t)(4 * sq + (w >> 1)) * 1024 + h * 64 + 16 * nt + fr] = hc[nt]; }
+    } else { if (w == 0 && fq == 0 && !(a.p2mask & 32)) {
+#pragma unroll
+        for (int nt = 0; nt < 4; ++nt) a.out[O_RGH_P + (size_t)sq * 1024 + h * 64 + 16 * nt + fr] = hc[nt]; } }
+    lds_barrier();
+}
+
+constexpr int CV_GB = 131072;
+__device__ __forceinline__ void cv_unit(const Args& a, LAS unsigned char* lds, int s, int sb0, int sb1, const f32x2 (&cw)[31], f32x2 cb) {
     const int tid = threadIdx.x, lane = tid & 63, w = __builtin_amdgcn_readfirstlane(tid >> 6);
     const bf16* V = (const bf16*)(a.ws + WS_V); bf16* VN = (bf16*)(a.ws + WS_XN);
     int row0; const float* cvbuf = nullptr;
     if (s < NB) row0 = s * TP; else { const int q = s - NB; row0 = MP + q * DS; cvbuf = a.in[4] + (size_t)q * 30 * 1024; }
-    unsigned vin[46];
-#pragma unroll
-    for (int i = 0; i < 46; ++i) {
-        const int j = t0 + i;
-        if (j < 30) { if (cvbuf) { const f32x2 f = *(const f32x2*)(cvbuf + j * 1024 + 2 * tid); vin[i] = pk2(f.x, f.y); } else vin[i] = 0u; }
-        else vin[i] = *(const unsigned*)(V + (size_t)(row0 + j - 30) * 1024 + 2 * tid);
-    }
-    f32x2 o[16];
-#pragma unroll
-    for (int k = 0; k < 16; ++k) o[k] = cb;
-#pragma unroll
-    for (int i = 0; i < 46; ++i) {
-        const f32x2 x = (f32x2){bflo(vin[i]), bfhi(vin[i])};
-#pragma unroll
-        for (int k = 0; k < 16; ++k) { const int tap = i - k; if (tap >= 0 && tap <= 30) o[k] = cw[tap] * x + o[k]; }
-    }
-    LAS float* cbuf = (LAS float*)lds;
-#pragma unroll
-    for (int k = 0; k < 16; ++k) *(LAS f32x2*)(cbuf + k * 1024 + 2 * tid) = o[k];
+    unsigned win[30], cur[16], nxt[16];
+    if (cvbuf) {
+#pragma unroll
+        for (int i = 0; i < 30; ++i) { const f32x2 f = *(const f32x2*)(cvbuf + i * 1024 + 2 * tid); win[i] = pk2(f.x, f.y); }
+    } else {
+#pragma unroll
+        for (int i = 0; i < 30; ++i) { const int j = 16 * sb0 + i - 30; const unsigned u = *(const unsigned*)(V + (size_t)(row0 + (j < 0 ? 0 : j)) * 1024 + 2 * tid); win[i] = j < 0 ? 0u : u; }
+    }
+#pragma unroll
+    for (int i = 0; i < 16; ++i) { cur[i] = *(const unsigned*)(V + (size_t)(row0 + 16 * sb0 + i) * 1024 + 2 * tid); nxt[i] = 0u; }
+    const LAS f32x4* gl = (const LAS f32x4*)(lds + CV_GB) + lane; const LAS f32x4* bl = (const LAS f32x4*)(lds + CV_GB + 4096) + lane;
+    for (int sb = sb0; sb < sb1; ++sb) {
+        { const int sbn = sb + 1 < sb1 ? sb + 1 : sb;
+#pragma unroll
+            for (int i = 0; i < 16; ++i) nxt[i] = *(const unsigned*)(V + (size_t)(row0 + 16 * sbn + i) * 1024 + 2 * tid);
+        }
+        f32x2 o[16];
+#pragma unroll
+        for (int k = 0; k < 16; ++k) o[k] = cb;
+#pragma unroll
+        for (int i = 0; i < 46; ++i) {
+            const unsigned u = i < 30 ? win[i] : cur[i - 30];
+            const f32x2 x = (f32x2){bflo(u), bfhi(u)};
+#pragma unroll
+            for (int k = 0; k < 16; ++k) { const int tap = i - k; if (tap >= 0 && tap <= 30 && !(a.p2mask & 128)) o[k] = cw[tap] * x + o[k]; }
+        }
+        LAS float* cbuf = (LAS float*)(lds + ((sb - sb0) & 1) * 65536);
+#pragma unroll
+        for (int k = 0; k < 16; ++k) *(LAS f32x2*)(cbuf + k * 1024 + 2 * tid) = o[k];
+#pragma unroll
+        for (int i = 0; i < 14; ++i) win[i] = win[i + 16];
+#pragma unroll
+        for (int i = 0; i < 16; ++i) win[14 + i] = cur[i];
+        lds_barrier();
+#pragma unroll
+        for (int rr = 0; rr < 2; ++rr) {
+            const int row = 2 * w + rr;
+            f32x4 v[4]; float sum = 0.f;
+#pragma unroll
+            for (int j = 0; j < 4; ++j) { v[j] = *(const LAS f32x4*)(cbuf + row * 1024 + 4 * lane + 256 * j); sum += (v[j].x + v[j].y) + (v[j].z + v[j].w); }
+            const float mean = wave_sum(sum) * (1.f / 1024.f); float q = 0.f;
+#pragma unroll
+            for (int j = 0; j < 4; ++j) { v[j] = v[j] - mean; q += (v[j].x * v[j].x + v[j].y * v[j].y) + (v[j].z * v[j].z + v[j].w * v[j].w); }
+            const float rstd = 1.0f / sqrtf(wave_sum(q) * (1.f / 1024.f) + EPS);
+            v2u* dst = (v2u*)(VN + (size_t)(row0 + 16 * sb + row) * 1024) + lane;
+#pragma unroll
+            for (int j = 0; j < 4; ++j) {
+                const f32x4 y = v[j] * rstd * gl[64 * j] + bl[64 * j];
+                v2u ov; ov.x = pk2(fsilu(y.x), fsilu(y.y)); ov.y = pk2(fsilu(y.z), fsilu(y.w)); if (!(a.p2mask & 64)) dst[64 * j] = ov;
+            }
+        }
+#pragma unroll
+        for (int i = 0; i < 16; ++i) cur[i] = nxt[i];
+    }
+    lds_barrier();
+}
+
+constexpr size_t CTL_BAR = 36864;
+constexpr int LDS_BARST = 143360;
+#define XB_TMO      128
+#define XB_XCNT(j)  (256  + 64 * (j))
+#define XB_XSUB(j)  (1280 + 64 * (j))
+#define XB_XGEN(j)  (2304 + 64 * (j))
+#define XB_TOP      3328
+#define XB_TOPGEN   3392
+#define XCD_BAR_WORDS 3456
+#define XB_SPIN_CAP (1u << 18)
+
+__device__ __forceinline__ unsigned xb_ld(unsigned* p)              { return __hip_atomic_load(p, __ATOMIC_RELAXED, __HIP_MEMORY_SCOPE_AGENT); }
+__device__ __forceinline__ unsigned xb_add(unsigned* p, unsigned v) { return __hip_atomic_fetch_add(p, v, __ATOMIC_RELAXED, __HIP_MEMORY_SCOPE_AGENT); }
+__device__ __forceinline__ unsigned xb_xcc_id() { return (unsigned)__builtin_amdgcn_s_getreg((3 << 11) | 20) & 0xFu; }
+#define XB_SPIN(cond, bar) do { unsigned _sp = 0; while (cond) { __builtin_amdgcn_s_sleep(1); \
+    if ((++_sp & 255u) == 0u) { if (xb_ld(&(bar)[XB_TMO])) break; if (_sp > XB_SPIN_CAP) { atomicAdd(&(bar)[XB_TMO], 1u); break; } } } } while (0)
+
+struct XcdBarrier {
+    unsigned* bar; unsigned x;
+    volatile LAS unsigned* st;
+};
+
+__device__ __forceinline__ XcdBarrier xcd_barrier_post(unsigned* bar, volatile LAS unsigned* st) {
+    XcdBarrier b; b.bar = bar; b.x = xb_xcc_id(); b.st = st;
+    if (threadIdx.x == 0) (void)xb_add(&bar[XB_XCNT(b.x)], 1u);
+    return b;
+}
+__device__ __forceinline__ void xcd_barrier_complete(unsigned* bar, unsigned x, unsigned& nloc, unsigned& nx) {
+    const unsigned G = gridDim.x * gridDim.y * gridDim.z;
+    unsigned sum, cnt, mine, sp = 0u;
+    for (;;) {
+        sum = 0u; cnt = 0u; mine = 0u;
+#pragma unroll
+        for (unsigned j = 0; j < 16; ++j) { const unsigned c = xb_ld(&bar[XB_XCNT(j)]); sum += c; cnt += (c > 0u) ? 1u : 0u; mine = (j == x) ? c : mine; }
+        if (sum == G) break;
+        __builtin_amdgcn_s_sleep(1);
+        if ((++sp & 255u) == 0u) { if (xb_ld(&bar[XB_TMO])) break; if (sp > XB_SPIN_CAP) { atomicAdd(&bar[XB_TMO], 1u); break; } }
+    }
+    nloc = mine > 0u ? mine : 1u; nx = cnt > 0u ? cnt : 1u;
+}
+
+__device__ __forceinline__ void xcd_barrier(const XcdBarrier& b) {
+    asm volatile("s_waitcnt vmcnt(0)" ::: "memory");
     __syncthreads();
-#pragma unroll
-    for (int rr = 0; rr < 2; ++rr) {
-        const int row = 2 * w + rr;
-        f32x4 v[4]; float sum = 0.f;
-#pragma unroll
-        for (int j = 0; j < 4; ++j) { v[j] = *(const LAS f32x4*)(cbuf + row * 1024 + 4 * lane + 256 * j); sum += (v[j].x + v[j].y) + (v[j].z + v[j].w); }
-        const float mean = wave_sum(sum) * (1.f / 1024.f); float q = 0.f;
-#pragma unroll
-        for (int j = 0; j < 4; ++j) { v[j] = v[j] - mean; q += (v[j].x * v[j].x + v[j].y * v[j].y) + (v[j].z * v[j].z + v[j].w * v[j].w); }
-        const float rstd = 1.0f / sqrtf(wave_sum(q) * (1.f / 1024.f) + EPS);
-        v2u* dst = (v2u*)(VN + (size_t)(row0 + t0 + row) * 1024) + lane;
-#pragma unroll
-        for (int j = 0; j < 4; ++j) {
-            const f32x4 g = *((const f32x4*)a.in[17] + lane + 64 * j), b = *((const f32x4*)a.in[18] + lane + 64 * j);
-            const f32x4 y = v[j] * rstd * g + b;
-            v2u ov; ov.x = pk2(fsilu(y.x), fsilu(y.y)); ov.y = pk2(fsilu(y.z), fsilu(y.w)); dst[64 * j] = ov;
+    if (threadIdx.x == 0) {
+        unsigned* bar = b.bar;
+        __builtin_amdgcn_s_waitcnt(0);
+        unsigned nloc = b.st[0], nx = b.st[1];
+        if (nloc == 0u) { xcd_barrier_complete(bar, b.x, nloc, nx); b.st[0] = nloc; b.st[1] = nx; }
+        const unsigned old = xb_add(&bar[XB_XSUB(b.x)], 1u);
+        const unsigned gen = old / nloc;
+        if (old + 1u == (gen + 1u) * nloc) {
+            __builtin_amdgcn_fence(__ATOMIC_RELEASE, "agent");
+            asm volatile("s_waitcnt vmcnt(0)" ::: "memory");
+            const unsigned og = xb_add(&bar[XB_TOP], 1u);
+            const unsigned tg = og / nx;
+            if (og + 1u == (tg + 1u) * nx) xb_add(&bar[XB_TOPGEN], 1u);
+            else XB_SPIN(xb_ld(&bar[XB_TOPGEN]) == tg, bar);
+            __builtin_amdgcn_fence(__ATOMIC_ACQUIRE, "agent");
+            xb_add(&bar[XB_XGEN(b.x)], 1u);
+            asm volatile("s_waitcnt vmcnt(0)" ::: "memory");
+        } else {
+            XB_SPIN(xb_ld(&bar[XB_XGEN(b.x)]) == gen, bar);
+            __builtin_amdgcn_fence(__ATOMIC_ACQUIRE, "agent");
+            asm volatile("s_waitcnt vmcnt(0)" ::: "memory");
         }
     }
     __syncthreads();
@@ -595,33 +708,38 @@
 #define IN(k) (lo <= (k) && (k) < hi)
 #define BOTH(k) (IN(k) && IN((k) + 1))
     unsigned char* ws = args.ws;
-
-    if (IN(0)) { p0_prologue(args, lds, gw, NGW, wave, lane); if (BOTH(0)) grid.sync(); }
+    if (tid < 2) ((volatile LAS unsigned*)(lds + LDS_BARST))[tid] = 0u;
+    __syncthreads();
+    const XcdBarrier bar = xcd_barrier_post((unsigned*)(ws + CTL_BAR), (volatile LAS unsigned*)(lds + LDS_BARST));
+    if (args.ph_lo < 0) grid.sync();
+
+    if (IN(0)) { p0_prologue(args, lds, gw, NGW, wave, lane); if (BOTH(0)) xcd_barrier(bar); }
 
     if (IN(1)) {
         pg8::Gemm g{(const bf16*)(ws + WS_XN), (const bf16*)(ws + WS_WIN), M, DIN, 1024}; pg8::StaticOrder S; S.init(M, DIN, G, bx);
         Epi1 E{(bf16*)(ws + WS_XR), (bf16*)(ws + WS_GR), (bf16*)(ws + WS_V), (bf16*)(ws + WS_GC)};
         pg8::gemm_phase<Epi1, pg8::StaticOrder, PG8_ALIGN, PG8_SP2>(lds, g, S, E);
-        if (BOTH(1)) grid.sync();
+        if (BOTH(1)) xcd_barrier(bar);
     }
 
     if (IN(2)) {
         __syncthreads();
-        for (int it = bx; it < NB * 16; it += G) rg_item(args, lds, it >> 4, it & 15);
-        {
+        if (args.p2mask & 1) for (int it = bx; it < NB * 16; it += G) rg_item<false>(args, lds, it >> 4, it & 15);
+        if (args.p2mask & 2) {
+            for (int i = tid; i < 2048; i += 512) ((LAS float*)(lds + CV_GB))[i] = (i < 1024) ? args.in[17][i] : args.in[18][i - 1024];
             f32x2 cw[31];
 #pragma unroll
             for (int k = 0; k < 31; ++k) cw[k] = *(const f32x2*)(args.in[15] + k * 1024 + 2 * tid);
             const f32x2 cb = *(const f32x2*)(args.in[16] + 2 * tid);
-            constexpr int NCV_P = NB * (TP / 16), NCV = NCV_P + DB * (DS / 16);
-            for (int it = bx; it < NCV; it += G) {
-                int s, t0;
-                if (it < NCV_P) { s = it / (TP / 16); t0 = (it - s * (TP / 16)) * 16; } else { const int r = it - NCV_P; s = NB + (r >> 1); t0 = (r & 1) * 16; }
-                cv_item(args, lds, s, t0, cw, cb);
-            }
-        }
-        for (int it = bx; it < DB * 16; it += G) rg_item(args, lds, NB + (it >> 4), it & 15);
-        {
+            __syncthreads();
+            for (int it = bx; it < NB * 16 + DB; it += G) {
+                int s, sb0, sb1;
+                if (it < NB * 16) { s = it >> 4; const int j = it & 15; sb0 = j ? 8 * j + 1 : 0; sb1 = 8 * j + 9; } else { s = NB + (it - NB * 16); sb0 = 0; sb1 = 2; }
+                cv_unit(args, lds, s, sb0, sb1, cw, cb);
+            }
+        }
+        if (args.p2mask & 4) for (int it = G - 1 - bx; it < 128; it += G) rg_item<true>(args, lds, it >> 4, it & 15);
+        if (args.p2mask & 8) {
             const bf16* XR = (const bf16*)(ws + WS_XR); const bf16* V = (const bf16*)(ws + WS_V);
             const int gt = vcu * 512 + tid, NGT = G * 512;
             for (int i = gt; i < NSEQ * 33 * 512; i += NGT) {
@@ -633,14 +751,14 @@
                 else { const int r2 = rr - 3; const unsigned u = *(const unsigned*)(V + (size_t)(row0 + T - 30 + r2) * 1024 + 2 * c2); *(f32x2*)(o30 + r2 * 1024 + 2 * c2) = (f32x2){bflo(u), bfhi(u)}; }
             }
         }
-        if (BOTH(2)) grid.sync();
+        if (BOTH(2)) xcd_barrier(bar);
     }
 
     if (IN(3)) {
         pg8::Gemm g{(const bf16*)(ws + WS_XN), (const bf16*)(ws + WS_W2), M, 1024, 1024}; pg8::StaticOrder S; S.init(M, 1024, G, bx);
         Epi2 E{(bf16*)(ws + WS_YCAT), (const bf16*)(ws + WS_GC), args.in[20]};
         pg8::gemm_phase<Epi2, pg8::StaticOrder, PG8_ALIGN, PG8_SP2>(lds, g, S, E);
-        if (BOTH(3)) grid.sync();
+        if (BOTH(3)) xcd_barrier(bar);
     }
 
     if (IN(4)) {
@@ -666,15 +784,19 @@
     if (grid < 0) return;
     Args a{};
     for (int i = 0; i < 23; ++i) a.in[i] = (const float*)d_in[i];
-    a.out = (float*)d_out; a.ws = (unsigned char*)d_ws;
+    a.out = (float*)d_out; a.ws = (unsigned char*)d_ws; a.p2mask = 15;
     void* kargs[] = {&a};
+#define ZERO_CTL() (void)hipMemsetAsync(d_ws, 0, 65536, stream)
 #ifdef PROBE_DBL
     const int cuts[4] = {0, PROBE_DBL + 1, PROBE_DBL + 1, 5}; const int los[3] = {0, PROBE_DBL, PROBE_DBL + 1};
-    for (int li = 0; li < 3; ++li) { a.ph_lo = los[li]; a.ph_hi = cuts[li + 1]; if (a.ph_lo >= a.ph_hi) continue;
+    for (int li = 0; li < 3; ++li) { a.ph_lo = los[li]; a.ph_hi = cuts[li + 1]; if (a.ph_lo >= a.ph_hi) continue; ZERO_CTL();
+#ifdef PROBE_P2MASK
+        a.p2mask = (li == 1) ? PROBE_P2MASK : 15;
+#endif
         hipError_t e = hipLaunchCooperativeKernel((const void*)hymba_fwd, dim3(grid), dim3(512), kargs, LDS_BYTES, stream);
         if (e != hipSuccess) fprintf(stderr, "kernel_launch: cooperative launch failed: %s (grid %d)\n", hipGetErrorString(e), grid); }
 #else
-    a.ph_lo = 0; a.ph_hi = 5;
+    a.ph_lo = 0; a.ph_hi = 5; ZERO_CTL();
     hipError_t e = hipLaunchCooperativeKernel((const void*)hymba_fwd, dim3(grid), dim3(512), kargs, LDS_BYTES, stream);
     if (e != hipSuccess) fprintf(stderr, "kernel_launch: cooperative launch failed: %s (grid %d)\n", hipGetErrorString(e), grid);
 #endif
```

Measured after the change: 887.8 us. 10.3% less time.
